# Performance work log

Measured on AMD Instinct MI355X. Metric: run time of the kernel, lower is better.

Reference implementation:

```python
"""Hybrid diffusion / flow-matching backbone block over latent tokens with a context prefix.

Inputs:
  x      (BATCH, SEQ, D_MODEL)      noisy latent tokens, flattened grid of width GRID_W
  c      (BATCH, D_MODEL)           per-sample conditioning (timestep + pooled condition)
  ctx    (BATCH, CTX_LEN, D_MODEL)  context tokens (no grid, no position)
  c_ctx  (D_MODEL,)                 learned constant conditioning vector for context tokens
  per-layer weights stacked along a leading DEPTH axis, plus a final RMSNorm gain.
Output:
  latent stream (BATCH, SEQ, D_MODEL) after DEPTH layers and a final RMSNorm.

Each layer (shared by context and latent tokens):
  adaLN-modulated RMSNorm -> single combined q/k/v projection whose columns are split
  into two parallel head groups:
    A) differential attention (two softmax maps, difference weights values, learned
       lambda, per-head RMSNorm, 2-D axial rotary on latent q/k)
    B) 2-D neighbourhood attention over a clamped min(8,ROWS) x 16 grid window with a
       learned per-head 2-D relative position bias
  latent queries read their latent keys plus ALL context keys in one softmax; context
  queries read context keys only -> concatenation over head groups -> output projection
  -> gated residual; adaLN-modulated RMSNorm -> squared-ReLU MLP -> gated residual.
"""
import math
import jax, jax.numpy as jnp
from jax import lax

D_MODEL = 1024
BATCH = 32
SEQ = 2048
DEPTH = 1

GRID_W = 64
CTX_LEN = 256
HEAD_DIM = 64
MIX_WIDTH = D_MODEL
DIFF_WIDTH = MIX_WIDTH // 2
NA_WIDTH = MIX_WIDTH - DIFF_WIDTH
DIFF_HEADS = DIFF_WIDTH // (2 * HEAD_DIM)
NA_HEADS = NA_WIDTH // HEAD_DIM
NA_KH_MAX = 8
NA_KW = 16
D_FF = 4 * D_MODEL
ROPE_BASE = 10000.0
ROPE_FREQS = HEAD_DIM // 4
Q_BLOCK = 128
EPS = 1e-6
NEG_INF = -1e30


def rmsnorm(x, g):
    xf = x.astype(jnp.float32)
    y = xf * lax.rsqrt(jnp.mean(xf * xf, axis=-1, keepdims=True) + EPS)
    return (y * g.astype(jnp.float32)).astype(x.dtype)


def modulate(h, shift, scale):
    return h * (1.0 + scale) + shift


def adaln_chunks(cond, w_mod_l, b_mod_l):
    mod = jax.nn.silu(cond) @ w_mod_l + b_mod_l
    return jnp.split(mod, 6, axis=-1)


def squared_relu_mlp(h, w1, w2):
    return jnp.square(jax.nn.relu(h @ w1)) @ w2


def axial_rope_tables(rows, cols):
    inv = ROPE_BASE ** (-jnp.arange(ROPE_FREQS, dtype=jnp.float32) / ROPE_FREQS)
    ang = jnp.stack([rows, cols], axis=-1).astype(jnp.float32)[..., None] * inv
    return jnp.cos(ang), jnp.sin(ang)


def apply_axial_rope(x, cos, sin):
    shape = x.shape
    xr = x.reshape(shape[:-1] + (2, 2, ROPE_FREQS))
    bshape = (shape[1],) + (1,) * (x.ndim - 3) + (2, ROPE_FREQS)
    c = cos.reshape(bshape).astype(x.dtype)
    s = sin.reshape(bshape).astype(x.dtype)
    x1 = xr[..., 0, :]
    x2 = xr[..., 1, :]
    out = jnp.stack([x1 * c - x2 * s, x1 * s + x2 * c], axis=-2)
    return out.reshape(shape)


def unpack_q(q):
    B, L = q.shape[:2]
    q_d = q[..., :DIFF_WIDTH].reshape(B, L, DIFF_HEADS, 2, HEAD_DIM)
    q_n = q[..., DIFF_WIDTH:].reshape(B, L, NA_HEADS, HEAD_DIM)
    return q_d, q_n


def unpack_kv(kv):
    B, L = kv.shape[:2]
    k_d = kv[..., :DIFF_WIDTH].reshape(B, L, DIFF_HEADS, 2, HEAD_DIM)
    k_n = kv[..., DIFF_WIDTH:MIX_WIDTH].reshape(B, L, NA_HEADS, HEAD_DIM)
    v_d = kv[..., MIX_WIDTH:MIX_WIDTH + DIFF_WIDTH].reshape(B, L, DIFF_HEADS, 2 * HEAD_DIM)
    v_n = kv[..., MIX_WIDTH + DIFF_WIDTH:].reshape(B, L, NA_HEADS, HEAD_DIM)
    return k_d, k_n, v_d, v_n


def diff_lambda(lq1, lk1, lq2, lk2, lam_init):
    f = jnp.float32
    return (jnp.exp(jnp.sum(lq1.astype(f) * lk1.astype(f)))
            - jnp.exp(jnp.sum(lq2.astype(f) * lk2.astype(f))) + lam_init)


def diff_attend(qi, k, v, lam):
    s = jnp.einsum('bqhid,bkhid->bhiqk', qi, k).astype(jnp.float32) * HEAD_DIM ** -0.5
    p = jax.nn.softmax(s, axis=-1)
    a = p[:, :, 0] - lam * p[:, :, 1]
    return jnp.einsum('bhqk,bkhd->bqhd', a.astype(v.dtype), v)


def diff_head_norm(o, g, lam_init):
    return rmsnorm(o, g) * (1.0 - lam_init)


def diff_attention_latent(q, k, v, k_ctx, v_ctx, lam):
    B, S = q.shape[:2]
    keys = jnp.concatenate([k, k_ctx], axis=1)
    vals = jnp.concatenate([v, v_ctx], axis=1)
    nb = S // Q_BLOCK
    qb = jnp.moveaxis(q.reshape((B, nb, Q_BLOCK) + q.shape[2:]), 1, 0)
    o = lax.map(lambda qi: diff_attend(qi, keys, vals, lam), qb)
    return jnp.moveaxis(o, 0, 1).reshape(B, S, DIFF_HEADS, 2 * HEAD_DIM)


def softmax_attention(q, k, v):
    s = jnp.einsum('bqhd,bkhd->bhqk', q, k).astype(jnp.float32) * HEAD_DIM ** -0.5
    p = jax.nn.softmax(s, axis=-1)
    return jnp.einsum('bhqk,bkhd->bqhd', p.astype(v.dtype), v)


def neighbourhood_attention_latent(q, k, v, k_ctx, v_ctx, rpb):
    B, S, H, dh = q.shape
    rows = S // GRID_W
    kh = min(NA_KH_MAX, rows)
    qg = q.reshape(B, rows, GRID_W, H, dh)
    kg = k.reshape(B, rows, GRID_W, H, dh)
    vg = v.reshape(B, rows, GRID_W, H, dh)
    jq = jnp.arange(GRID_W)
    col_start = jnp.clip(jq - NA_KW // 2, 0, GRID_W - NA_KW)
    in_win = (jq[None, :] >= col_start[:, None]) & (jq[None, :] < col_start[:, None] + NA_KW)
    dc_idx = jnp.clip(jq[None, :] - jq[:, None] + NA_KW - 1, 0, 2 * NA_KW - 2)
    kr = jnp.arange(kh)
    scale = HEAD_DIM ** -0.5

    def row_block(r):
        start = jnp.clip(r - kh // 2, 0, rows - kh)
        q_r = lax.dynamic_index_in_dim(qg, r, axis=1, keepdims=False)
        k_s = lax.dynamic_slice_in_dim(kg, start, kh, axis=1)
        v_s = lax.dynamic_slice_in_dim(vg, start, kh, axis=1)
        s_lat = jnp.einsum('bqhd,bxkhd->bhqxk', q_r, k_s).astype(jnp.float32) * scale
        dr_idx = start + kr - r + NA_KH_MAX - 1
        bias = jnp.transpose(rpb[:, dr_idx][:, :, dc_idx], (0, 2, 1, 3))
        s_lat = jnp.where(in_win[:, None, :], s_lat + bias.astype(jnp.float32), NEG_INF)
        s_lat = s_lat.reshape(B, H, GRID_W, kh * GRID_W)
        s_ctx = jnp.einsum('bqhd,bchd->bhqc', q_r, k_ctx).astype(jnp.float32) * scale
        p = jax.nn.softmax(jnp.concatenate([s_lat, s_ctx], axis=-1), axis=-1).astype(v.dtype)
        n_lat = kh * GRID_W
        o = (jnp.einsum('bhqn,bnhd->bqhd', p[..., :n_lat], v_s.reshape(B, n_lat, H, dh))
             + jnp.einsum('bhqc,bchd->bqhd', p[..., n_lat:], v_ctx))
        return o

    o = lax.map(row_block, jnp.arange(rows))
    return jnp.moveaxis(o, 0, 1).reshape(B, S, H, dh)


def setup_inputs(seed: int = 0) -> dict:
    key = jax.random.key(seed)
    ks = jax.random.split(key, 19)

    def nrm(k, shape, s):
        return s * jax.random.normal(k, shape, jnp.float32)

    return {
        'x': nrm(ks[0], (BATCH, SEQ, D_MODEL), 1.0),
        'c': nrm(ks[1], (BATCH, D_MODEL), 1.0),
        'ctx': nrm(ks[2], (BATCH, CTX_LEN, D_MODEL), 1.0),
        'c_ctx': nrm(ks[3], (D_MODEL,), 1.0),
        'w_mod': nrm(ks[4], (DEPTH, D_MODEL, 6 * D_MODEL), 0.5 * D_MODEL ** -0.5),
        'b_mod': nrm(ks[5], (DEPTH, 6 * D_MODEL), 0.02),
        'norm1_g': 1.0 + nrm(ks[6], (DEPTH, D_MODEL), 0.02),
        'w_in': nrm(ks[7], (DEPTH, D_MODEL, 3 * MIX_WIDTH), D_MODEL ** -0.5),
        'lam_q1': nrm(ks[8], (DEPTH, HEAD_DIM), 0.1),
        'lam_k1': nrm(ks[9], (DEPTH, HEAD_DIM), 0.1),
        'lam_q2': nrm(ks[10], (DEPTH, HEAD_DIM), 0.1),
        'lam_k2': nrm(ks[11], (DEPTH, HEAD_DIM), 0.1),
        'diff_subln_g': 1.0 + nrm(ks[12], (DEPTH, 2 * HEAD_DIM), 0.02),
        'na_rpb': nrm(ks[13], (DEPTH, NA_HEADS, 2 * NA_KH_MAX - 1, 2 * NA_KW - 1), 0.1),
        'w_out': nrm(ks[14], (DEPTH, MIX_WIDTH, D_MODEL), MIX_WIDTH ** -0.5),
        'norm2_g': 1.0 + nrm(ks[15], (DEPTH, D_MODEL), 0.02),
        'w_fc1': nrm(ks[16], (DEPTH, D_MODEL, D_FF), D_MODEL ** -0.5),
        'w_fc2': nrm(ks[17], (DEPTH, D_FF, D_MODEL), D_FF ** -0.5),
        'final_g': 1.0 + nrm(ks[18], (D_MODEL,), 0.02),
    }


def reference(x, c, ctx, c_ctx, w_mod, b_mod, norm1_g, w_in, lam_q1, lam_k1, lam_q2, lam_k2,
              diff_subln_g, na_rpb, w_out, norm2_g, w_fc1, w_fc2, final_g):
    B, S, _ = x.shape
    pos = jnp.arange(S)
    cos, sin = axial_rope_tables(pos // GRID_W, pos % GRID_W)
    for l in range(DEPTH):
        lam_init = 0.8 - 0.6 * math.exp(-0.3 * l)
        lam = diff_lambda(lam_q1[l], lam_k1[l], lam_q2[l], lam_k2[l], lam_init)
        sh_a, sc_a, g_a, sh_m, sc_m, g_m = [m[:, None, :] for m in adaln_chunks(c, w_mod[l], b_mod[l])]
        csh_a, csc_a, cg_a, csh_m, csc_m, cg_m = adaln_chunks(c_ctx, w_mod[l], b_mod[l])

        h = modulate(rmsnorm(x, norm1_g[l]), sh_a, sc_a)
        hc = modulate(rmsnorm(ctx, norm1_g[l]), csh_a, csc_a)
        proj = h @ w_in[l]
        q_d, q_n = unpack_q(proj[..., :MIX_WIDTH])
        k_d, k_n, v_d, v_n = unpack_kv(proj[..., MIX_WIDTH:])
        kc_d, kc_n, vc_d, vc_n = unpack_kv(hc @ w_in[l, :, MIX_WIDTH:])
        q_d = apply_axial_rope(q_d, cos, sin)
        k_d = apply_axial_rope(k_d, cos, sin)
        o_d = diff_head_norm(diff_attention_latent(q_d, k_d, v_d, kc_d, vc_d, lam),
                             diff_subln_g[l], lam_init)
        o_n = neighbourhood_attention_latent(q_n, k_n, v_n, kc_n, vc_n, na_rpb[l])
        mixed = jnp.concatenate([o_d.reshape(B, S, DIFF_WIDTH), o_n.reshape(B, S, NA_WIDTH)], axis=-1)

        if l < DEPTH - 1:
            qc_d, qc_n = unpack_q(hc @ w_in[l, :, :MIX_WIDTH])
            oc_d = diff_head_norm(diff_attend(qc_d, kc_d, vc_d, lam), diff_subln_g[l], lam_init)
            oc_n = softmax_attention(qc_n, kc_n, vc_n)
            mixed_c = jnp.concatenate([oc_d.reshape(B, CTX_LEN, DIFF_WIDTH),
                                       oc_n.reshape(B, CTX_LEN, NA_WIDTH)], axis=-1)
            ctx = ctx + cg_a * (mixed_c @ w_out[l])
            hc2 = modulate(rmsnorm(ctx, norm2_g[l]), csh_m, csc_m)
            ctx = ctx + cg_m * squared_relu_mlp(hc2, w_fc1[l], w_fc2[l])

        x = x + g_a * (mixed @ w_out[l])
        h2 = modulate(rmsnorm(x, norm2_g[l]), sh_m, sc_m)
        x = x + g_m * squared_relu_mlp(h2, w_fc1[l], w_fc2[l])
    return rmsnorm(x, final_g)
```

## Files before the change

kernel.hip:

```cpp
#include <hip/hip_runtime.h>
#include <hip/hip_cooperative_groups.h>
#include <cstdio>
#include <cstdint>

namespace cg = cooperative_groups;
typedef unsigned short bf16_t;
typedef float f32x4 __attribute__((ext_vector_type(4)));
typedef float f32x2 __attribute__((ext_vector_type(2)));
typedef unsigned u32x4 __attribute__((ext_vector_type(4)));
typedef unsigned u32x2 __attribute__((ext_vector_type(2)));
typedef __bf16 bf16x2_t __attribute__((ext_vector_type(2)));

constexpr int NB = 32, SEQ = 2048, DM = 1024, CTX = 256, FF = 4096, NQKV = 3072, NKVC = 2048;
constexpr int MLAT = NB * SEQ, MCTX = NB * CTX, MALL = MLAT + MCTX;
constexpr int MODN = 6 * DM;
constexpr float EPS = 1e-6f;
constexpr float LOG2E = 1.4426950408889634f;
constexpr float C2 = 0.125f * LOG2E;
constexpr float LAM_INIT = 0.2f;
constexpr float NEGBIG = -1e30f;

constexpr size_t MiB = 1u << 20;
constexpr size_t WS_CTL = 0;
constexpr size_t WS_MOD = 1 * MiB;
constexpr size_t WS_BIAS1 = 2 * MiB;
constexpr size_t WS_ROPE = 3 * MiB;
constexpr size_t WS_LAM = 3 * MiB + 65536;
constexpr size_t WS_ZERO_BYTES = 3 * MiB;
constexpr size_t WS_SSQ1 = 4 * MiB;
constexpr size_t WS_SSQ2 = 8 * MiB;
constexpr size_t WS_WIN = 12 * MiB;
constexpr size_t WS_WOUT = 18 * MiB;
constexpr size_t WS_W1 = 20 * MiB;
constexpr size_t WS_W2 = 28 * MiB;
constexpr size_t WS_KVC = 36 * MiB;
constexpr size_t WS_A2 = 84 * MiB;
constexpr size_t WS_MIX = 212 * MiB;
constexpr size_t WS_A1 = 340 * MiB;
constexpr size_t WS_QKV = 484 * MiB;
constexpr size_t WS_HID = 340 * MiB;
constexpr size_t WS_END = 868 * MiB;

struct Params {
    const float *x, *c, *ctx, *c_ctx, *w_mod, *b_mod, *norm1_g, *w_in, *lam_q1, *lam_k1, *lam_q2, *lam_k2, *subln_g, *rpb, *w_out, *norm2_g, *w_fc1, *w_fc2, *final_g;
    float* out; unsigned char* ws;
};

__device__ __forceinline__ unsigned pk2(float lo, float hi) { f32x2 v = {lo, hi}; bf16x2_t b = __builtin_convertvector(v, bf16x2_t); return __builtin_bit_cast(unsigned, b); }
__device__ __forceinline__ float bf_lo(unsigned w) { return __uint_as_float(w << 16); }
__device__ __forceinline__ float bf_hi(unsigned w) { return __uint_as_float(w & 0xffff0000u); }
__device__ __forceinline__ float bf2f(bf16_t v) { return __uint_as_float(((unsigned)v) << 16); }
__device__ __forceinline__ float wave_sum(float v) {
#pragma unroll
    for (int o = 1; o < 64; o <<= 1) v += __shfl_xor(v, o);
    return v;
}
__device__ __forceinline__ float wave_max(float v) {
#pragma unroll
    for (int o = 1; o < 64; o <<= 1) v = fmaxf(v, __shfl_xor(v, o));
    return v;
}
__host__ __device__ __forceinline__ int win_src_col(int n) {
    const bool perm = (n < 512) || (n >= 1024 && n < 1536);
    if (!perm) return n;
    const int nd = n & 63, base = n - nd, i = nd >> 1, par = nd & 1;
    const int old = (i < 16 ? i : 32 + (i - 16)) + 16 * par;
    return base + old;
}

template <bool PERMW>
__device__ __forceinline__ void transpose_item(const float* __restrict__ W, int K, int N, bf16_t* __restrict__ WT, float* scr, int item, int lane) {
    const int nblk = N / 32, kb = item / nblk, nb = item % nblk, k0 = 64 * kb, n0 = 32 * nb;
    const int nsrc = PERMW ? win_src_col(n0 + (lane & 31)) : (n0 + (lane & 31));
#pragma unroll 8
    for (int i = 0; i < 32; ++i) { const int kk = 2 * i + (lane >> 5); scr[kk * 33 + (lane & 31)] = W[(size_t)(k0 + kk) * N + nsrc]; }
    __builtin_amdgcn_s_waitcnt(0xC07F); asm volatile("" ::: "memory");
    const int c = lane & 7;
#pragma unroll
    for (int j = 0; j < 4; ++j) { const int n = (lane >> 3) + 8 * j; const float* s = scr + (8 * c) * 33 + n;
        u32x4 o; o.x = pk2(s[0 * 33], s[1 * 33]); o.y = pk2(s[2 * 33], s[3 * 33]); o.z = pk2(s[4 * 33], s[5 * 33]); o.w = pk2(s[6 * 33], s[7 * 33]);
        *(u32x4*)(WT + (size_t)(n0 + n) * K + k0 + 8 * c) = o; }
    __builtin_amdgcn_s_waitcnt(0xC07F); asm volatile("" ::: "memory");
}
template <int NR, bool SILU>
__device__ __forceinline__ void small_mm_task(const float* __restrict__ src, size_t src_stride, const float* __restrict__ last_row, const float* __restrict__ W, int N,
                                              int k0, int n0, float* out, size_t out_stride, const float* __restrict__ bias, float* scr, int lane) {
#pragma unroll
    for (int r = 0; r < NR; ++r) {
        const float* sr = (last_row && r == NR - 1) ? last_row : src + (size_t)r * src_stride;
        float v = sr[k0 + lane];
        if (SILU) v = v / (1.0f + __expf(-v));
        scr[r * 64 + lane] = v;
    }
    __builtin_amdgcn_s_waitcnt(0xC07F); asm volatile("" ::: "memory");
    float acc[NR];
#pragma unroll
    for (int r = 0; r < NR; ++r) acc[r] = 0.f;
#pragma unroll 1
    for (int kk = 0; kk < 64; kk += 4) {
        const float w0 = W[(size_t)(k0 + kk + 0) * N + n0 + lane], w1 = W[(size_t)(k0 + kk + 1) * N + n0 + lane];
        const float w2 = W[(size_t)(k0 + kk + 2) * N + n0 + lane], w3 = W[(size_t)(k0 + kk + 3) * N + n0 + lane];
#pragma unroll
        for (int r = 0; r < NR; ++r) { const f32x4 s = *(const f32x4*)(scr + r * 64 + kk); acc[r] += s.x * w0 + s.y * w1 + s.z * w2 + s.w * w3; }
    }
    const float bv = (bias && k0 == 0) ? bias[n0 + lane] : 0.f;
#pragma unroll
    for (int r = 0; r < NR; ++r) atomicAdd(out + (size_t)r * out_stride + n0 + lane, acc[r] + bv);
    __builtin_amdgcn_s_waitcnt(0xC07F); asm volatile("" ::: "memory");
}

__device__ __forceinline__ void phase_prep_a(const Params& p, float* scr  , int gw, int NGW, int lane) {
    unsigned char* ws = p.ws;
    constexpr int T_MOD = (MODN / 64) * (DM / 64);
    constexpr int I_IN = (DM / 64) * (NQKV / 32), I_OUT = (DM / 64) * (DM / 32), I_1 = (DM / 64) * (FF / 32), I_2 = (FF / 64) * (DM / 32);
    constexpr int T_ALL = T_MOD + I_IN + I_OUT + I_1 + I_2 + 17;
    for (int t = gw; t < T_ALL; t += NGW) {
        int r = t;
        if (r < T_MOD) { const int nb = r % (MODN / 64), kc = r / (MODN / 64);
            small_mm_task<33, true>(p.c, DM, p.c_ctx, p.w_mod, MODN, kc * 64, nb * 64, (float*)(ws + WS_MOD), MODN, p.b_mod, scr, lane); continue; }
        r -= T_MOD;
        if (r < I_IN) { transpose_item<true>(p.w_in, DM, NQKV, (bf16_t*)(ws + WS_WIN), scr, r, lane); continue; } r -= I_IN;
        if (r < I_OUT) { transpose_item<false>(p.w_out, DM, DM, (bf16_t*)(ws + WS_WOUT), scr, r, lane); continue; } r -= I_OUT;
        if (r < I_1) { transpose_item<false>(p.w_fc1, DM, FF, (bf16_t*)(ws + WS_W1), scr, r, lane); continue; } r -= I_1;
        if (r < I_2) { transpose_item<false>(p.w_fc2, FF, DM, (bf16_t*)(ws + WS_W2), scr, r, lane); continue; } r -= I_2;
        if (r < 16) {
            const int pos = 4 * r + (lane >> 4), f = lane & 15;
            const float inv = powf(10000.0f, -(float)f / 16.0f);
            const float ang = (float)pos * inv;
            float* T = (float*)(ws + WS_ROPE) + (pos * 16 + f) * 2;
            T[0] = cosf(ang); T[1] = sinf(ang);
        } else {
            const float a = wave_sum(p.lam_q1[lane] * p.lam_k1[lane]), b = wave_sum(p.lam_q2[lane] * p.lam_k2[lane]);
            if (lane == 0) *(float*)(ws + WS_LAM) = expf(a) - expf(b) + LAM_INIT;
        }
    }
}
__device__ __forceinline__ void phase_prep_b(const Params& p, float* scr, int gw, int NGW, int lane) {
    unsigned char* ws = p.ws;
    const float* mod = (const float*)(ws + WS_MOD);
    constexpr int T_B1 = (FF / 64) * (DM / 64);
    for (int t = gw; t < T_B1; t += NGW) { const int nb = t % (FF / 64), kc = t / (FF / 64);
        small_mm_task<32, false>(mod + 3 * DM, MODN, nullptr, p.w_fc1, FF, kc * 64, nb * 64, (float*)(ws + WS_BIAS1), FF, nullptr, scr, lane); }
    bf16_t* A1 = (bf16_t*)(ws + WS_A1);
    for (int row = gw; row < MALL; row += NGW) {
        const float* xr; const float* mrow;
        if (row < MLAT) { xr = p.x + (size_t)row * DM; mrow = mod + (size_t)(row >> 11) * MODN; }
        else { xr = p.ctx + (size_t)(row - MLAT) * DM; mrow = mod + (size_t)32 * MODN; }
        f32x4 v[4]; float ss = 0.f;
#pragma unroll
        for (int j = 0; j < 4; ++j) { v[j] = *((const f32x4*)xr + lane + 64 * j); ss += (v[j].x * v[j].x + v[j].y * v[j].y) + (v[j].z * v[j].z + v[j].w * v[j].w); }
        const float rstd = rsqrtf(wave_sum(ss) * (1.0f / DM) + EPS);
#pragma unroll
        for (int j = 0; j < 4; ++j) {
            const int col = 4 * lane + 256 * j;
            const f32x4 g = *(const f32x4*)(p.norm1_g + col), sh = *(const f32x4*)(mrow + col), sc = *(const f32x4*)(mrow + DM + col);
            const f32x4 h = (v[j] * rstd) * g * (sc + 1.0f) + sh;
            u32x2 o; o.x = pk2(h.x, h.y); o.y = pk2(h.z, h.w);
            *(u32x2*)(A1 + (size_t)row * DM + col) = o;
        }
    }
}
struct E_QKV {
    static constexpr bool SSQ = false;
    bf16_t* qkv; bf16_t* kvc; const float* rope;
    struct Col {};
    __device__ __forceinline__ float rowval(int) const { return 0.f; }
    __device__ __forceinline__ Col col_prep(int, int) const { return Col{}; }
    __device__ __forceinline__ float epi8(int row, int col0, const Col&, const float (&a)[8], float) const {
        float v[8];
#pragma unroll
        for (int j = 0; j < 8; ++j) v[j] = a[j];
        if (row < MLAT) {
            const bool rope_cols = (col0 < 512) || (col0 >= 1024 && col0 < 1536);
            if (rope_cols) {
                const int s = row & (SEQ - 1), gr = s >> 6, gc = s & 63;
                const int i0 = (col0 & 63) >> 1, pos = (i0 >= 16) ? gc : gr, f0 = i0 & 15;
                const f32x4* T = (const f32x4*)(rope + (pos * 16 + f0) * 2);
                const f32x4 t0 = T[0], t1 = T[1];
                const float cs[4] = {t0.x, t0.z, t1.x, t1.z}, sn[4] = {t0.y, t0.w, t1.y, t1.w};
#pragma unroll
                for (int q = 0; q < 4; ++q) { const float x1 = v[2 * q], x2 = v[2 * q + 1]; v[2 * q] = x1 * cs[q] - x2 * sn[q]; v[2 * q + 1] = x1 * sn[q] + x2 * cs[q]; }
            }
            if (col0 < 1024) {
#pragma unroll
                for (int j = 0; j < 8; ++j) v[j] *= C2;
            }
            u32x4 o; o.x = pk2(v[0], v[1]); o.y = pk2(v[2], v[3]); o.z = pk2(v[4], v[5]); o.w = pk2(v[6], v[7]);
            *(u32x4*)(qkv + (size_t)row * NQKV + col0) = o;
        } else if (col0 >= 1024) {
            u32x4 o; o.x = pk2(v[0], v[1]); o.y = pk2(v[2], v[3]); o.z = pk2(v[4], v[5]); o.w = pk2(v[6], v[7]);
            *(u32x4*)(kvc + (size_t)(row - MLAT) * NKVC + (col0 - 1024)) = o;
        }
        return 0.f;
    }
};
struct E_OUT {
    static constexpr bool SSQ = true;
    const float* x; float* x1; bf16_t* a2; const float* mod; const float* g2;
    struct Col { float ga[8], gm[8]; };
    __device__ __forceinline__ float rowval(int) const { return 0.f; }
    __device__ __forceinline__ Col col_prep(int b, int col0) const {
        Col c; const float* m = mod + (size_t)b * MODN;
#pragma unroll
        for (int j = 0; j < 8; ++j) { c.ga[j] = m[2 * DM + col0 + j]; c.gm[j] = g2[col0 + j] * (1.0f + m[4 * DM + col0 + j]); }
        return c;
    }
    __device__ __forceinline__ float epi8(int row, int col0, const Col& c, const float (&a)[8], float) const {
        const size_t off = (size_t)row * DM + col0;
        const f32x4 x0 = *(const f32x4*)(x + off), x4 = *(const f32x4*)(x + off + 4);
        float v[8] = {x0.x, x0.y, x0.z, x0.w, x4.x, x4.y, x4.z, x4.w}; float ss = 0.f;
#pragma unroll
        for (int j = 0; j < 8; ++j) { v[j] += c.ga[j] * a[j]; ss += v[j] * v[j]; }
        *(f32x4*)(x1 + off) = (f32x4){v[0], v[1], v[2], v[3]}; *(f32x4*)(x1 + off + 4) = (f32x4){v[4], v[5], v[6], v[7]};
        u32x4 o; o.x = pk2(v[0] * c.gm[0], v[1] * c.gm[1]); o.y = pk2(v[2] * c.gm[2], v[3] * c.gm[3]); o.z = pk2(v[4] * c.gm[4], v[5] * c.gm[5]); o.w = pk2(v[6] * c.gm[6], v[7] * c.gm[7]);
        *(u32x4*)(a2 + off) = o;
        return ss;
    }
};
struct E_FC1 {
    static constexpr bool SSQ = false;
    const float* ssq1; const float* bias1; bf16_t* hid;
    struct Col { float bs[8]; };
    __device__ __forceinline__ float rowval(int row) const {
        const f32x4* s = (const f32x4*)(ssq1 + (size_t)row * 16); const f32x4 a = s[0], b = s[1], c = s[2], d = s[3];
        const float t = ((a.x + a.y) + (a.z + a.w)) + ((b.x + b.y) + (b.z + b.w)) + ((c.x + c.y) + (c.z + c.w)) + ((d.x + d.y) + (d.z + d.w));
        return rsqrtf(t * (1.0f / DM) + EPS);
    }
    __device__ __forceinline__ Col col_prep(int b, int col0) const { Col c;
#pragma unroll
        for (int j = 0; j < 8; ++j) c.bs[j] = bias1[(size_t)b * FF + col0 + j];
        return c; }
    __device__ __forceinline__ float epi8(int row, int col0, const Col& c, const float (&a)[8], float rv) const {
        float v[8];
#pragma unroll
        for (int j = 0; j < 8; ++j) { const float z = fmaxf(rv * a[j] + c.bs[j], 0.f); v[j] = z * z; }
        u32x4 o; o.x = pk2(v[0], v[1]); o.y = pk2(v[2], v[3]); o.z = pk2(v[4], v[5]); o.w = pk2(v[6], v[7]);
        *(u32x4*)(hid + (size_t)row * FF + col0) = o;
        return 0.f;
    }
};
struct E_FC2 {
    static constexpr bool SSQ = true;
    float* xio; const float* mod;
    struct Col { float gm[8]; };
    __device__ __forceinline__ float rowval(int) const { return 0.f; }
    __device__ __forceinline__ Col col_prep(int b, int col0) const { Col c; const float* m = mod + (size_t)b * MODN + 5 * DM + col0;
#pragma unroll
        for (int j = 0; j < 8; ++j) c.gm[j] = m[j];
        return c; }
    __device__ __forceinline__ float epi8(int row, int col0, const Col& c, const float (&a)[8], float) const {
        const size_t off = (size_t)row * DM + col0;
        const f32x4 x0 = *(const f32x4*)(xio + off), x4 = *(const f32x4*)(xio + off + 4);
        float v[8] = {x0.x, x0.y, x0.z, x0.w, x4.x, x4.y, x4.z, x4.w}; float ss = 0.f;
#pragma unroll
        for (int j = 0; j < 8; ++j) { v[j] += c.gm[j] * a[j]; ss += v[j] * v[j]; }
        *(f32x4*)(xio + off) = (f32x4){v[0], v[1], v[2], v[3]}; *(f32x4*)(xio + off + 4) = (f32x4){v[4], v[5], v[6], v[7]};
        return ss;
    }
};

__device__ __forceinline__ int opaque_tid() { int t = threadIdx.x; asm volatile("" : "+v"(t)); return t; }
namespace pg8 {
#define PG8_LAS __attribute__((address_space(3)))
typedef unsigned short bf16_t;
typedef short bf16x8 __attribute__((ext_vector_type(8)));
typedef float f32x4 __attribute__((ext_vector_type(4)));
typedef unsigned u32x4 __attribute__((ext_vector_type(4)));
constexpr int BM = 256, BK = 64, HALF = 128, HTB = HALF * BK * 2  , STAGE_BYTES = 8 * HTB, NXCD = 8, WGM = 8;

__host__ __device__ __forceinline__ int lds_byte(int r, int c) { const int st = (r >> 4) * 2 + (c >> 5), rr = r & 15, cc = c & 31, ob = rr * 64 + cc * 2; return st * 1024 + (ob ^ (((ob >> 9) & 1) << 5)); }
__host__ __device__ __forceinline__ void stage_rc(int b, int& R, int& C) { const int st = b / 1024, sb = b % 1024, swz = sb ^ (((sb >> 9) & 1) << 5); R = (st >> 1) * 16 + swz / 64; C = (st & 1) * 32 + (swz % 64) / 2; }
__host__ __device__ __forceinline__ int perm32(int rho) { const int n = rho >> 4, i = rho & 15; return 8 * (i >> 2) + 4 * n + (i & 3); }

struct Unit { int pm, pn; };
struct Gemm { const bf16_t* A; const bf16_t* Bt; int M, N, K; };

struct StaticOrder {
    int nM, nN, nwg, G, c;
    __host__ __device__ void init(int M, int N, int G_, int c_) { nM = M / BM; nN = N / BM; nwg = nM * nN; G = G_; c = c_; }
    __host__ __device__ bool next(int i, Unit& u) const {
        const long L = (long)i * G + c; if (L >= nwg) return false;
        int wgid = (int)L; { const int q = nwg / NXCD, r = nwg % NXCD, xcd = wgid % NXCD, off = wgid / NXCD; wgid = (xcd < r ? xcd * (q + 1) : r * (q + 1) + (xcd - r) * q) + off; }
        const int nig = WGM * nN, gid = wgid / nig, fm = gid * WGM, gsz = (nM - fm) < WGM ? (nM - fm) : WGM;
        u.pm = fm + ((wgid % nig) % gsz); u.pn = (wgid % nig) / gsz; return true;
    }
    __device__ __forceinline__ void a_ready(const Unit&) const {}
    __device__ __forceinline__ void done(const Unit&) const {}
};


template <class Epi, class Sched, bool ALIGN_EPI = false, bool SP2 = false>
__device__ __forceinline__ void gemm_phase(PG8_LAS unsigned char* lds, const Gemm g, const Sched& S, const Epi& E) {
    const int tid = opaque_tid(), wid = __builtin_amdgcn_readfirstlane(tid >> 6), lane = tid & 63, wr = wid >> 2, wc = wid & 3, fr = lane & 15, fq = lane >> 4;
    const int K = g.K, nt = K / BK;
    unsigned voffA[2], voffB[2];
#pragma unroll
    for (int i = 0; i < 2; ++i) { int R, C; stage_rc(tid * 16 + i * 8192, R, C); const int Rb = Epi::PERM ? ((R & ~31) + perm32(R & 31)) : R;
        voffA[i] = (unsigned)(R * K + C) * 2u; voffB[i] = (unsigned)(Rb * K + C) * 2u; }
    const size_t kstep = (size_t)(BK * 2);
    const size_t hstep = (size_t)HALF * K * 2;
    const size_t tstep = 2 * hstep;
    const unsigned ldsw = (unsigned)wid * 1024u;
    const int aoff = lds_byte(wr * 64 + fr, fq * 8), boff = lds_byte(wc * 32 + fr, fq * 8);
#define PG8_SA(b, h) (((b) * 2 + (h)) * HTB)
#define PG8_SB(b, h) ((4 + (b) * 2 + (h)) * HTB)
#define PG8_STAGE(bufoff, gbase, voff) do { _Pragma("unroll") for (int _i = 0; _i < 2; ++_i) \
        __builtin_amdgcn_global_load_lds((const unsigned*)((const char*)(gbase) + (voff)[_i]), (PG8_LAS unsigned*)(lds + (bufoff) + ldsw + _i * 8192), 16, 0, 0); } while (0)
#define PG8_LDA(dst, b, h) do { _Pragma("unroll") for (int m = 0; m < 4; ++m) _Pragma("unroll") for (int k = 0; k < 2; ++k) dst[m][k] = *(const PG8_LAS bf16x8*)(lds + PG8_SA(b, h) + aoff + m * 2048 + k * 1024); } while (0)
#define PG8_LDB(dst, b, h) do { _Pragma("unroll") for (int n = 0; n < 2; ++n) _Pragma("unroll") for (int k = 0; k < 2; ++k) dst[n][k] = *(const PG8_LAS bf16x8*)(lds + PG8_SB(b, h) + boff + n * 2048 + k * 1024); } while (0)
#define PG8_MMA(ai, bj, At, Bt) do { __builtin_amdgcn_s_setprio(1); _Pragma("unroll") for (int m = 0; m < 4; ++m) _Pragma("unroll") for (int n = 0; n < 2; ++n) _Pragma("unroll") for (int k = 0; k < 2; ++k) \
        acc[ai][bj][m][n] = __builtin_amdgcn_mfma_f32_16x16x32_bf16(Bt[n][k], At[m][k], acc[ai][bj][m][n], 0, 0, 0); __builtin_amdgcn_s_setprio(0); } while (0)
#define PG8_WAIT_V(n) asm volatile("s_waitcnt vmcnt(" #n ")" ::: "memory")
#define PG8_WAIT_L(n) asm volatile("s_waitcnt lgkmcnt(" #n ")" ::: "memory")
#define PG8_BAR __builtin_amdgcn_s_barrier()
#define PG8_SCHED __builtin_amdgcn_sched_barrier(0)
    Unit cur, nxt; int ui = 0;
    if (!S.next(0, cur)) return;
    f32x4 acc[2][2][4][2];
#pragma unroll
    for (int a = 0; a < 2; ++a)
#pragma unroll
        for (int b = 0; b < 2; ++b)
#pragma unroll
            for (int m = 0; m < 4; ++m)
#pragma unroll
                for (int n = 0; n < 2; ++n) acc[a][b][m][n] = (f32x4){0.f, 0.f, 0.f, 0.f};
    bf16x8 At[4][2], B0[2][2], B1[2][2];
    const char* cA = (const char*)g.A + (size_t)cur.pm * tstep; const char* cB = (const char*)g.Bt + (size_t)cur.pn * tstep;
    S.a_ready(cur);
    if constexpr (SP2) {
        PG8_STAGE(PG8_SB(0, 0), cB, voffB); PG8_STAGE(PG8_SB(0, 1), cB + hstep, voffB); PG8_STAGE(PG8_SA(0, 0), cA, voffA); PG8_STAGE(PG8_SA(0, 1), cA + hstep, voffA);
        if (wr == 1) PG8_BAR;
        PG8_WAIT_V(2); PG8_BAR;
        PG8_STAGE(PG8_SB(1, 0), cB + kstep, voffB); PG8_STAGE(PG8_SA(1, 0), cA + kstep, voffA); PG8_STAGE(PG8_SB(1, 1), cB + hstep + kstep, voffB);
        PG8_WAIT_V(6); PG8_BAR;
    } else {
        PG8_STAGE(PG8_SB(0, 0), cB, voffB); PG8_STAGE(PG8_SA(0, 0), cA, voffA); PG8_STAGE(PG8_SB(0, 1), cB + hstep, voffB); PG8_STAGE(PG8_SA(0, 1), cA + hstep, voffA);
        if (wr == 1) PG8_BAR;
        PG8_WAIT_V(4); PG8_BAR;
        PG8_STAGE(PG8_SB(1, 0), cB + kstep, voffB); PG8_STAGE(PG8_SA(1, 0), cA + kstep, voffA); PG8_STAGE(PG8_SB(1, 1), cB + hstep + kstep, voffB);
        PG8_WAIT_V(6); PG8_BAR;
    }
    for (;;) {
        const bool has_next = S.next(ui + 1, nxt);
        const char* nA = has_next ? (const char*)g.A + (size_t)nxt.pm * tstep : cA; const char* nB = has_next ? (const char*)g.Bt + (size_t)nxt.pn * tstep : cB;
        for (int t = 0; t < nt; t += 2) {
            const bool last = (t == nt - 2);
            const char* a1 = cA + (size_t)(t + 1) * kstep;
            const char* a2 = last ? nA : cA + (size_t)(t + 2) * kstep; const char* b2 = last ? nB : cB + (size_t)(t + 2) * kstep;
            const char* a3 = a2 + kstep; const char* b3 = b2 + kstep;
            if (last && has_next) S.a_ready(nxt);
            if constexpr (SP2) {
            PG8_LDB(B0, 0, 0); PG8_LDB(B1, 0, 1); PG8_SCHED; PG8_LDA(At, 0, 0); PG8_STAGE(PG8_SA(1, 1), a1 + hstep, voffA);
            PG8_WAIT_V(8); PG8_WAIT_L(0); PG8_BAR; PG8_MMA(0, 0, At, B0); PG8_MMA(0, 1, At, B1); PG8_BAR; PG8_SCHED;
            PG8_LDA(At, 0, 1); PG8_STAGE(PG8_SB(0, 0), b2, voffB); PG8_STAGE(PG8_SB(0, 1), b2 + hstep, voffB); PG8_STAGE(PG8_SA(0, 0), a2, voffA);
            PG8_WAIT_V(8); PG8_WAIT_L(0); PG8_BAR; PG8_MMA(1, 0, At, B0); PG8_MMA(1, 1, At, B1); PG8_BAR; PG8_SCHED;
            PG8_LDB(B0, 1, 0); PG8_LDB(B1, 1, 1); PG8_SCHED; PG8_LDA(At, 1, 0); PG8_STAGE(PG8_SA(0, 1), a2 + hstep, voffA);
            PG8_WAIT_V(8); PG8_WAIT_L(0); PG8_BAR; PG8_MMA(0, 0, At, B0); PG8_MMA(0, 1, At, B1); PG8_BAR; PG8_SCHED;
            PG8_LDA(At, 1, 1); PG8_STAGE(PG8_SB(1, 0), b3, voffB); PG8_STAGE(PG8_SB(1, 1), b3 + hstep, voffB); PG8_STAGE(PG8_SA(1, 0), a3, voffA);
            PG8_WAIT_V(8); PG8_WAIT_L(0); PG8_BAR; PG8_MMA(1, 0, At, B0); PG8_MMA(1, 1, At, B1); PG8_BAR; PG8_SCHED;
            } else {
            PG8_LDB(B0, 0, 0); PG8_SCHED; PG8_LDA(At, 0, 0); PG8_STAGE(PG8_SA(1, 1), a1 + hstep, voffA);
            PG8_WAIT_L(8); PG8_BAR; PG8_WAIT_L(0); PG8_MMA(0, 0, At, B0); PG8_BAR; PG8_SCHED;
            PG8_LDB(B1, 0, 1); PG8_STAGE(PG8_SB(0, 0), b2, voffB);
            PG8_BAR; PG8_WAIT_L(0); PG8_MMA(0, 1, At, B1); PG8_BAR;
            PG8_LDA(At, 0, 1); PG8_STAGE(PG8_SA(0, 0), a2, voffA);
            PG8_BAR; PG8_WAIT_L(0); PG8_MMA(1, 0, At, B0); PG8_BAR; PG8_SCHED;
            PG8_STAGE(PG8_SB(0, 1), b2 + hstep, voffB);
            PG8_WAIT_V(6); PG8_BAR; PG8_MMA(1, 1, At, B1); PG8_BAR;
            PG8_LDB(B0, 1, 0); PG8_SCHED; PG8_LDA(At, 1, 0); PG8_STAGE(PG8_SA(0, 1), a2 + hstep, voffA);
            PG8_WAIT_L(8); PG8_BAR; PG8_WAIT_L(0); PG8_MMA(0, 0, At, B0); PG8_BAR; PG8_SCHED;
            PG8_LDB(B1, 1, 1); PG8_STAGE(PG8_SB(1, 0), b3, voffB);
            PG8_BAR; PG8_WAIT_L(0); PG8_MMA(0, 1, At, B1); PG8_BAR;
            PG8_LDA(At, 1, 1); PG8_STAGE(PG8_SA(1, 0), a3, voffA);
            PG8_BAR; PG8_WAIT_L(0); PG8_MMA(1, 0, At, B0); PG8_BAR; PG8_SCHED;
            PG8_STAGE(PG8_SB(1, 1), b3 + hstep, voffB);
            PG8_WAIT_V(6); PG8_BAR; PG8_MMA(1, 1, At, B1); PG8_BAR;
            }
        }
        if constexpr (ALIGN_EPI) { if (wr == 0) PG8_BAR; }
        if constexpr (!Epi::AFTER_DRAIN) { E(acc, cur, wr, wc, fr, fq); S.done(cur); }
        if (!has_next) break;
#pragma unroll
        for (int a = 0; a < 2; ++a)
#pragma unroll
            for (int b = 0; b < 2; ++b)
#pragma unroll
                for (int m = 0; m < 4; ++m)
#pragma unroll
                    for (int n = 0; n < 2; ++n) acc[a][b][m][n] = (f32x4){0.f, 0.f, 0.f, 0.f};
        cur = nxt; cA = nA; cB = nB; ++ui;
        if constexpr (ALIGN_EPI) { if (wr == 1) PG8_BAR; }
    }
    PG8_WAIT_V(0);
    if constexpr (!ALIGN_EPI) { if (wr == 0) PG8_BAR; }
    PG8_BAR;
    if constexpr (Epi::AFTER_DRAIN) { E.fused(acc, cur, wr, wc, fr, fq, lds, wid, lane); S.done(cur); }
#undef PG8_SA
#undef PG8_SB
#undef PG8_STAGE
#undef PG8_LDA
#undef PG8_LDB
#undef PG8_MMA
#undef PG8_WAIT_V
#undef PG8_WAIT_L
#undef PG8_BAR
#undef PG8_SCHED
}
}


#define LAS __attribute__((address_space(3)))
template <class E8> struct EpiWrap {
    static constexpr bool PERM = true, AFTER_DRAIN = false;
    E8 e; float* ssq;
    __device__ __forceinline__ void operator()(const pg8::f32x4 (&acc)[2][2][4][2], const pg8::Unit& u, int wr, int wc, int fr, int fq) const {
        const int rowb = u.pm * 256 + wr * 64 + fr;
        const int b = (u.pm < 256) ? (u.pm >> 3) : 0;
        float rv[2][4], ss[2][4];
#pragma unroll
        for (int ai = 0; ai < 2; ++ai)
#pragma unroll
            for (int m = 0; m < 4; ++m) { rv[ai][m] = e.rowval(rowb + ai * 128 + m * 16); ss[ai][m] = 0.f; }
#pragma unroll
        for (int bj = 0; bj < 2; ++bj) {
            const int col0 = u.pn * 256 + bj * 128 + wc * 32 + 8 * fq;
            const typename E8::Col cc = e.col_prep(b, col0);
#pragma unroll
            for (int ai = 0; ai < 2; ++ai)
#pragma unroll
                for (int m = 0; m < 4; ++m) {
                    const pg8::f32x4 v0 = acc[ai][bj][m][0], v1 = acc[ai][bj][m][1];
                    const float a[8] = {v0[0], v0[1], v0[2], v0[3], v1[0], v1[1], v1[2], v1[3]};
                    ss[ai][m] += e.epi8(rowb + ai * 128 + m * 16, col0, cc, a, rv[ai][m]);
                    if (m & 1) asm volatile("" ::: "memory");
                }
        }
        if (E8::SSQ) {
#pragma unroll
            for (int ai = 0; ai < 2; ++ai)
#pragma unroll
                for (int m = 0; m < 4; ++m) { float s = ss[ai][m]; s += __shfl_xor(s, 16); s += __shfl_xor(s, 32);
                    if (fq == 0) ssq[(size_t)(rowb + ai * 128 + m * 16) * 16 + u.pn * 4 + wc] = s; }
        }
    }
};
struct QkvOrder {
    pg8::StaticOrder base; int G, c;
    __device__ __forceinline__ void init(int G_, int c_) { base.init(MLAT, NQKV, G_, c_); G = G_; c = c_; }
    __device__ __forceinline__ bool next(int i, pg8::Unit& u) const {
        if (base.next(i, u)) return true;
        const long L = (long)i * G + c - base.nwg; if (L < 0 || L >= 256) return false;
        const int id = (int)L, w = (id & 7) * 32 + (id >> 3);
        u.pm = 256 + (w >> 3); u.pn = 4 + (w & 7); return true;
    }
    __device__ __forceinline__ void a_ready(const pg8::Unit&) const {}
    __device__ __forceinline__ void done(const pg8::Unit&) const {}
};
__device__ __forceinline__ void phase_qkv(const Params& p, LAS unsigned char* lds) {
    unsigned char* ws = p.ws;
    pg8::Gemm g{(const bf16_t*)(ws + WS_A1), (const bf16_t*)(ws + WS_WIN), MALL, NQKV, DM};
    QkvOrder S; S.init((int)gridDim.x, (int)blockIdx.x);
    EpiWrap<E_QKV> E{{(bf16_t*)(ws + WS_QKV), (bf16_t*)(ws + WS_KVC), (const float*)(ws + WS_ROPE)}, nullptr};
    pg8::gemm_phase<EpiWrap<E_QKV>, QkvOrder, true, true>(lds, g, S, E);
}
__device__ __forceinline__ void phase_outproj(const Params& p, LAS unsigned char* lds) {
    unsigned char* ws = p.ws;
    pg8::Gemm g{(const bf16_t*)(ws + WS_MIX), (const bf16_t*)(ws + WS_WOUT), MLAT, DM, DM};
    pg8::StaticOrder S; S.init(MLAT, DM, (int)gridDim.x, (int)blockIdx.x);
    EpiWrap<E_OUT> E{{p.x, p.out, (bf16_t*)(ws + WS_A2), (const float*)(ws + WS_MOD), p.norm2_g}, (float*)(ws + WS_SSQ1)};
    pg8::gemm_phase<EpiWrap<E_OUT>, pg8::StaticOrder, true, true>(lds, g, S, E);
}
__device__ __forceinline__ void phase_fc1(const Params& p, LAS unsigned char* lds) {
    unsigned char* ws = p.ws;
    pg8::Gemm g{(const bf16_t*)(ws + WS_A2), (const bf16_t*)(ws + WS_W1), MLAT, FF, DM};
    pg8::StaticOrder S; S.init(MLAT, FF, (int)gridDim.x, (int)blockIdx.x);
    EpiWrap<E_FC1> E{{(const float*)(ws + WS_SSQ1), (const float*)(ws + WS_BIAS1), (bf16_t*)(ws + WS_HID)}, nullptr};
    pg8::gemm_phase<EpiWrap<E_FC1>, pg8::StaticOrder, true, true>(lds, g, S, E);
}
__device__ __forceinline__ void phase_fc2(const Params& p, LAS unsigned char* lds) {
    unsigned char* ws = p.ws;
    pg8::Gemm g{(const bf16_t*)(ws + WS_HID), (const bf16_t*)(ws + WS_W2), MLAT, DM, FF};
    pg8::StaticOrder S; S.init(MLAT, DM, (int)gridDim.x, (int)blockIdx.x);
    EpiWrap<E_FC2> E{{p.out, (const float*)(ws + WS_MOD)}, (float*)(ws + WS_SSQ2)};
    pg8::gemm_phase<EpiWrap<E_FC2>, pg8::StaticOrder, true, true>(lds, g, S, E);
}
constexpr int LDS_BYTES = 147456;

namespace att {
typedef short bf16x8 __attribute__((ext_vector_type(8)));
typedef short s16x4 __attribute__((ext_vector_type(4)));
typedef short v4i16_t __attribute__((ext_vector_type(4)));
typedef float f32x16 __attribute__((ext_vector_type(16)));
constexpr int RING_BUF = 32768;
constexpr int OFF_STAGE = 0;
constexpr int OFF_WSF = 135168;
constexpr int OFF_RPB = 137216;
constexpr float THR = 8.0f;
__device__ __forceinline__ int crow(int r, int hi) { return (r & 3) + 8 * (r >> 2) + 4 * hi; }
__device__ __forceinline__ s16x4 vtr(LAS const unsigned char* p) { return __builtin_bit_cast(s16x4, __builtin_amdgcn_ds_read_tr16_b64_v4i16((LAS v4i16_t*)p)); }
struct TileSrc { const bf16_t* k; const bf16_t* v; int pitch; };
template <int NP> struct Stage { u32x4 kreg[NP], vreg[NP]; };
template <int NP> __device__ __forceinline__ void stage_load(Stage<NP>& s, const TileSrc& src, int tid) {
#pragma unroll
    for (int i = 0; i < NP; ++i) { const int p = tid + 512 * i, key = p & 63, c = p >> 6;
        s.kreg[i] = *(const u32x4*)(src.k + (size_t)key * src.pitch + c * 8);
        const int kv = (c & 3) * 16 + ((p & 63) >> 2);
        s.vreg[i] = *(const u32x4*)(src.v + (size_t)kv * src.pitch + (c >> 2) * 32 + (p & 3) * 8); }
}
template <int NP> __device__ __forceinline__ void stage_write(const Stage<NP>& s, LAS unsigned char* buf, int tid) {
#pragma unroll
    for (int i = 0; i < NP; ++i) { const int p = tid + 512 * i;
        *(LAS u32x4*)(buf + p * 16) = s.kreg[i];
        *(LAS u32x4*)(buf + NP * 8192 + p * 16) = s.vreg[i]; }
}
template <int NC> struct WaveState { f32x16 o[NC]; float m, l; bf16x8 qr[4]; };
__device__ __forceinline__ void qkt(f32x16& p0, f32x16& p1, LAS const unsigned char* kslot, const bf16x8 (&qr)[4], int r32, int hi) {
    LAS const unsigned char* kb = kslot + hi * 1024 + r32 * 16;
#pragma unroll
    for (int d0 = 0; d0 < 4; ++d0) {
        const bf16x8 b0 = *(LAS const bf16x8*)(kb + d0 * 2048), b1 = *(LAS const bf16x8*)(kb + d0 * 2048 + 512);
        p0 = __builtin_amdgcn_mfma_f32_32x32x16_bf16(b0, qr[d0], p0, 0, 0, 0);
        p1 = __builtin_amdgcn_mfma_f32_32x32x16_bf16(b1, qr[d0], p1, 0, 0, 0);
    }
}
template <int NC> __device__ __forceinline__ void softmax_pv(f32x16& p0, f32x16& p1, WaveState<NC>& st, LAS const unsigned char* vl, LAS float* wsf, int r32, int hi) {
    float mx = fmaxf(p0[0], p1[0]);
#pragma unroll
    for (int r = 1; r < 16; ++r) mx = fmaxf(mx, fmaxf(p0[r], p1[r]));
    mx = fmaxf(mx, __shfl_xor(mx, 32));
    if (__any(mx > st.m + THR)) {
        const float mn = fmaxf(st.m, mx), alpha = __builtin_amdgcn_exp2f(st.m - mn);
        st.m = mn; st.l *= alpha;
        if (hi == 0) wsf[r32] = alpha;
#pragma unroll
        for (int r = 0; r < 16; ++r) { const float a = wsf[crow(r, hi)];
#pragma unroll
            for (int c = 0; c < NC; ++c) st.o[c][r] *= a; }
    }
    float rs = 0.f;
#pragma unroll
    for (int r = 0; r < 16; ++r) { p0[r] = __builtin_amdgcn_exp2f(p0[r] - st.m); p1[r] = __builtin_amdgcn_exp2f(p1[r] - st.m); rs += p0[r] + p1[r]; }
    st.l += rs;
    u32x4 pw[4];
#pragma unroll
    for (int i = 0; i < 4; ++i) { pw[0][i] = pk2(p0[2 * i], p0[2 * i + 1]); pw[1][i] = pk2(p0[8 + 2 * i], p0[9 + 2 * i]); pw[2][i] = pk2(p1[2 * i], p1[2 * i + 1]); pw[3][i] = pk2(p1[8 + 2 * i], p1[9 + 2 * i]); }
#pragma unroll
    for (int c = 0; c < NC; ++c)
#pragma unroll
        for (int s = 0; s < 4; ++s) {
            const s16x4 lo = vtr(vl + c * 4096 + s * 1024), hv = vtr(vl + c * 4096 + s * 1024 + 512);
            const bf16x8 vf = {lo[0], lo[1], lo[2], lo[3], hv[0], hv[1], hv[2], hv[3]};
            st.o[c] = __builtin_amdgcn_mfma_f32_32x32x16_bf16(__builtin_bit_cast(bf16x8, pw[s]), vf, st.o[c], 0, 0, 0);
        }
}
template <int NC> __device__ __forceinline__ void state_init(WaveState<NC>& st, const bf16_t* qrow) {
#pragma unroll
    for (int d0 = 0; d0 < 4; ++d0) st.qr[d0] = *(const bf16x8*)(qrow + 16 * d0);
#pragma unroll
    for (int c = 0; c < NC; ++c)
#pragma unroll
        for (int r = 0; r < 16; ++r) st.o[c][r] = 0.f;
    st.m = NEGBIG; st.l = 0.f;
}

__device__ __forceinline__ void diff_unit(const Params& p, LAS unsigned char* lds, const int tid, int b, int h, int qb, float lam) {
    const int lane = tid & 63, r32 = lane & 31, hi = lane >> 5, wid = __builtin_amdgcn_readfirstlane(tid >> 6), rg = wid & 3, map = wid >> 2;
    const bf16_t* qkv = (const bf16_t*)(p.ws + WS_QKV); const bf16_t* kvc = (const bf16_t*)(p.ws + WS_KVC); bf16_t* mix = (bf16_t*)(p.ws + WS_MIX);
    LAS float* wsf = (LAS float*)(lds + OFF_WSF) + wid * 64;
    const int lanebase = (4 * hi + ((lane & 15) >> 2)) * 64 + ((lane >> 4) & 1) * 32 + (lane & 3) * 8;
    WaveState<4> st;
    state_init<4>(st, qkv + (size_t)(b * SEQ + qb * 128 + rg * 32 + r32) * NQKV + 128 * h + 64 * map + 8 * hi);
    auto tile_src = [&](int t) -> TileSrc {
        if (t < 32) { const bf16_t* base = qkv + (size_t)(b * SEQ + t * 64) * NQKV; return TileSrc{base + 1024 + 128 * h, base + 2048 + 128 * h, NQKV}; }
        const bf16_t* base = kvc + (size_t)(b * CTX + (t - 32) * 64) * NKVC; return TileSrc{base + 128 * h, base + 1024 + 128 * h, NKVC}; };
    Stage<2> sg;
    stage_load<2>(sg, tile_src(0), tid); stage_write<2>(sg, lds, tid);
    __syncthreads();
    for (int t = 0; t < 36; ++t) {
        LAS unsigned char* cur = lds + (t & 1) * RING_BUF;
        if (t + 1 < 36) stage_load<2>(sg, tile_src(t + 1), tid);
        f32x16 p0, p1;
#pragma unroll
        for (int r = 0; r < 16; ++r) { p0[r] = 0.f; p1[r] = 0.f; }
        qkt(p0, p1, cur + map * 8192, st.qr, r32, hi);
        softmax_pv<4>(p0, p1, st, cur + 16384 + lanebase, wsf, r32, hi);
        if (t + 1 < 36) stage_write<2>(sg, lds + ((t + 1) & 1) * RING_BUF, tid);
        __syncthreads();
    }
    {   float lt = st.l + __shfl_xor(st.l, 32);
        if (hi == 0) wsf[r32] = 1.0f / lt;
        LAS float* stg = (LAS float*)(lds + OFF_STAGE);
#pragma unroll
        for (int r = 0; r < 16; ++r) { const float inv = wsf[crow(r, hi)]; const int R = map * 128 + rg * 32 + crow(r, hi);
#pragma unroll
            for (int c = 0; c < 4; ++c) stg[R * 132 + 32 * c + r32] = st.o[c][r] * inv; }
        __syncthreads();
        const int row = tid >> 2, part = tid & 3;
        float o[32]; float ss = 0.f;
#pragma unroll
        for (int i = 0; i < 8; ++i) { const f32x4 a = *(LAS const f32x4*)(stg + row * 132 + part * 32 + 4 * i), bb = *(LAS const f32x4*)(stg + (128 + row) * 132 + part * 32 + 4 * i);
#pragma unroll
            for (int e = 0; e < 4; ++e) { const float v = a[e] - lam * bb[e]; o[4 * i + e] = v; ss += v * v; } }
        ss += __shfl_xor(ss, 1); ss += __shfl_xor(ss, 2);
        const float rstd = rsqrtf(ss * (1.0f / 128.0f) + EPS) * (1.0f - LAM_INIT);
        bf16_t* dst = mix + (size_t)(b * SEQ + qb * 128 + row) * DM + 128 * h + part * 32;
#pragma unroll
        for (int i = 0; i < 4; ++i) { const f32x4 g0 = *(const f32x4*)(p.subln_g + part * 32 + 8 * i), g1 = *(const f32x4*)(p.subln_g + part * 32 + 8 * i + 4);
            u32x4 w; w.x = pk2(o[8 * i] * rstd * g0.x, o[8 * i + 1] * rstd * g0.y); w.y = pk2(o[8 * i + 2] * rstd * g0.z, o[8 * i + 3] * rstd * g0.w);
            w.z = pk2(o[8 * i + 4] * rstd * g1.x, o[8 * i + 5] * rstd * g1.y); w.w = pk2(o[8 * i + 6] * rstd * g1.z, o[8 * i + 7] * rstd * g1.w);
            *(u32x4*)(dst + 8 * i) = w; }
        __syncthreads();
    }
}
__device__ __forceinline__ void na_unit(const Params& p, LAS unsigned char* lds, const int tid, int b, int hh, int rg4) {
    const int lane = tid & 63, r32 = lane & 31, hi = lane >> 5, wid = __builtin_amdgcn_readfirstlane(tid >> 6);
    const bf16_t* qkv = (const bf16_t*)(p.ws + WS_QKV); const bf16_t* kvc = (const bf16_t*)(p.ws + WS_KVC); bf16_t* mix = (bf16_t*)(p.ws + WS_MIX);
    LAS float* wsf = (LAS float*)(lds + OFF_WSF) + wid * 64;
    LAS float* rpbL = (LAS float*)(lds + OFF_RPB);
    const int lanebase = (4 * hi + ((lane & 15) >> 2)) * 64 + ((lane >> 4) & 1) * 32 + (lane & 3) * 8;
    const int gr = 4 * rg4 + (wid >> 1), chh = wid & 1, jq = 32 * chh + r32;
    const int start = min(max(gr - 4, 0), 24), cs = min(max(jq - 8, 0), 48);
    const int kr_lo = min(max(4 * rg4 - 4, 0), 24), kr_hi = min(max(4 * rg4 - 1, 0), 24) + 7, nlat = kr_hi - kr_lo + 1, nt = nlat + 4;
    if (tid < 465) rpbL[tid] = p.rpb[hh * 465 + tid] * LOG2E;
    WaveState<2> st;
    state_init<2>(st, qkv + (size_t)(b * SEQ + gr * 64 + jq) * NQKV + 512 + 64 * hh + 8 * hi);
    auto tile_src = [&](int t) -> TileSrc {
        if (t < nlat) { const bf16_t* base = qkv + (size_t)(b * SEQ + (kr_lo + t) * 64) * NQKV; return TileSrc{base + 1536 + 64 * hh, base + 2560 + 64 * hh, NQKV}; }
        const bf16_t* base = kvc + (size_t)(b * CTX + (t - nlat) * 64) * NKVC; return TileSrc{base + 512 + 64 * hh, base + 1536 + 64 * hh, NKVC}; };
    Stage<1> sg;
    stage_load<1>(sg, tile_src(0), tid); stage_write<1>(sg, lds, tid);
    __syncthreads();
    for (int t = 0; t < nt; ++t) {
        LAS unsigned char* cur = lds + (t & 1) * RING_BUF;
        if (t + 1 < nt) stage_load<1>(sg, tile_src(t + 1), tid);
        const int kr = kr_lo + t;
        const bool lat = t < nlat;
        const bool active = !lat || (kr >= start && kr < start + 8);
        if (active) {
            f32x16 p0, p1;
#pragma unroll
            for (int r = 0; r < 16; ++r) { p0[r] = 0.f; p1[r] = 0.f; }
            qkt(p0, p1, cur, st.qr, r32, hi);
            if (lat) {
                const int dbase = (kr - gr + 7) * 31 + 15 - jq;
#pragma unroll
                for (int r = 0; r < 16; ++r) {
                    const int jk0 = crow(r, hi), jk1 = jk0 + 32;
                    const bool v0 = (jk0 >= cs) && (jk0 < cs + 16), v1 = (jk1 >= cs) && (jk1 < cs + 16);
                    const float b0 = rpbL[v0 ? dbase + jk0 : 0], b1 = rpbL[v1 ? dbase + jk1 : 0];
                    p0[r] = v0 ? p0[r] + b0 : NEGBIG; p1[r] = v1 ? p1[r] + b1 : NEGBIG;
                }
            }
            softmax_pv<2>(p0, p1, st, cur + 8192 + lanebase, wsf, r32, hi);
        }
        if (t + 1 < nt) stage_write<1>(sg, lds + ((t + 1) & 1) * RING_BUF, tid);
        __syncthreads();
    }
    {   float lt = st.l + __shfl_xor(st.l, 32);
        if (hi == 0) wsf[r32] = 1.0f / lt;
        LAS float* stg = (LAS float*)(lds + OFF_STAGE) + wid * (32 * 68);
#pragma unroll
        for (int r = 0; r < 16; ++r) { const float inv = wsf[crow(r, hi)];
#pragma unroll
            for (int c = 0; c < 2; ++c) stg[crow(r, hi) * 68 + 32 * c + r32] = st.o[c][r] * inv; }
        const int row = lane >> 1, half = lane & 1;
        bf16_t* dst = mix + (size_t)(b * SEQ + gr * 64 + 32 * chh + row) * DM + 512 + 64 * hh + half * 32;
#pragma unroll
        for (int i = 0; i < 4; ++i) { const f32x4 a = *(LAS const f32x4*)(stg + row * 68 + half * 32 + 8 * i), c4 = *(LAS const f32x4*)(stg + row * 68 + half * 32 + 8 * i + 4);
            u32x4 w; w.x = pk2(a.x, a.y); w.y = pk2(a.z, a.w); w.z = pk2(c4.x, c4.y); w.w = pk2(c4.z, c4.w);
            *(u32x4*)(dst + 8 * i) = w; }
        __syncthreads();
    }
}
}
__device__ __forceinline__ void phase_attn(const Params& p, LAS unsigned char* lds) {
    const int G = (int)gridDim.x, bx = (int)blockIdx.x, vcu = (G % 8 == 0) ? (bx % 8) * (G / 8) + bx / 8 : bx;
    const float lam = *(const float*)(p.ws + WS_LAM);
    const int tid = opaque_tid();
    for (int u = vcu; u < 2048; u += G) att::diff_unit(p, lds, tid, u >> 6, (u >> 4) & 3, u & 15, lam);
    for (int u = vcu; u < 2048; u += G) att::na_unit(p, lds, tid, u >> 6, (u >> 3) & 7, u & 7);
}

__device__ __forceinline__ void phase_final(const Params& p, int gw, int NGW, int lane) {
    const float* ssq2 = (const float*)(p.ws + WS_SSQ2);
    for (int row = gw; row < MLAT; row += NGW) {
        const float sv = (lane < 16) ? ssq2[(size_t)row * 16 + lane] : 0.f;
        const float rstd = rsqrtf(wave_sum(sv) * (1.0f / DM) + EPS);
        float* o = p.out + (size_t)row * DM;
#pragma unroll
        for (int j = 0; j < 4; ++j) { const int col = 4 * lane + 256 * j; const f32x4 v = *(const f32x4*)(o + col), g = *(const f32x4*)(p.final_g + col); *(f32x4*)(o + col) = v * rstd * g; }
    }
}

#ifndef PHASE_MASK
#define PHASE_MASK 255
#endif
typedef const Params __attribute__((address_space(4))) CParams;
__device__ __forceinline__ Params kparams() {
#if defined(__HIP_DEVICE_COMPILE__)
    CParams* k = (CParams*)__builtin_amdgcn_kernarg_segment_ptr(); asm volatile("" : "+s"(k)); return *k;
#else
    return Params{};
#endif
}
#define PH_IDS const int tid_ = opaque_tid(), wid = tid_ >> 6, lane = tid_ & 63, gw = blockIdx.x * 8 + wid, NGW = gridDim.x * 8
__global__ __launch_bounds__(512, 2) void k_mega(Params p_unused) {
    extern __shared__ __attribute__((aligned(16))) unsigned char lds[];
    cg::grid_group grid = cg::this_grid();
    if (PHASE_MASK & 1) { const Params p = kparams(); PH_IDS; phase_prep_a(p, (float*)lds + wid * 2112, gw, NGW, lane); }
    grid.sync();
    if (PHASE_MASK & 2) { const Params p = kparams(); PH_IDS; phase_prep_b(p, (float*)lds + wid * 2112, gw, NGW, lane); }
    grid.sync();
    if (PHASE_MASK & 4) { const Params p = kparams(); phase_qkv(p, (LAS unsigned char*)lds); }
    grid.sync();
    if (PHASE_MASK & 8) { const Params p = kparams(); phase_attn(p, (LAS unsigned char*)lds); }
    grid.sync();
    if (PHASE_MASK & 16) { const Params p = kparams(); phase_outproj(p, (LAS unsigned char*)lds); }
    grid.sync();
    if (PHASE_MASK & 32) { const Params p = kparams(); phase_fc1(p, (LAS unsigned char*)lds); }
    grid.sync();
    if (PHASE_MASK & 64) { const Params p = kparams(); phase_fc2(p, (LAS unsigned char*)lds); }
    grid.sync();
    if (PHASE_MASK & 128) { const Params p = kparams(); PH_IDS; phase_final(p, gw, NGW, lane); }
}

extern "C" void kernel_launch(void* const* d_in, const int* in_sizes, int n_in, void* d_out, int out_size, void* d_ws, size_t ws_size, hipStream_t stream) {
    if (n_in != 19 || in_sizes[0] != MLAT * DM || out_size != MLAT * DM || ws_size < WS_END) {
        fprintf(stderr, "kernel_launch: unexpected shapes: n_in %d in0 %d out %d ws %zu (need %zu)\n", n_in, n_in > 0 ? in_sizes[0] : -1, out_size, ws_size, (size_t)WS_END);
        return;
    }
    Params p{};
    const float** pf = (const float**)&p;
    for (int i = 0; i < 19; ++i) pf[i] = (const float*)d_in[i];
    p.out = (float*)d_out; p.ws = (unsigned char*)d_ws;
    unsigned char* ws = p.ws;
    static int grid_blocks = 0;
    if (grid_blocks == 0) {
        int dev = 0, cus = 0, per_cu = 0;
        (void)hipGetDevice(&dev);
        (void)hipDeviceGetAttribute(&cus, hipDeviceAttributeMultiprocessorCount, dev);
        (void)hipFuncSetAttribute((const void*)k_mega, hipFuncAttributeMaxDynamicSharedMemorySize, LDS_BYTES);
        (void)hipOccupancyMaxActiveBlocksPerMultiprocessor(&per_cu, (const void*)k_mega, 512, LDS_BYTES);
        if (per_cu < 1) { fprintf(stderr, "kernel_launch: occupancy query reports %d blocks per CU\n", per_cu); per_cu = 1; }
        grid_blocks = cus;
        (void)hipGetLastError();
    }
    (void)hipMemsetAsync(ws, 0, WS_ZERO_BYTES, stream);
    void* args[] = {&p};
    hipError_t e = hipLaunchCooperativeKernel((const void*)k_mega, dim3(grid_blocks), dim3(512), args, LDS_BYTES, stream);
    if (e != hipSuccess) fprintf(stderr, "kernel_launch: cooperative launch failed: %s (grid %d)\n", hipGetErrorString(e), grid_blocks);
}
```

Baseline: 3.083 ms.

## Replace grid syncs with XCD-hierarchical barrier and restructure GEMM epilogues

Replaces most cooperative grid.sync calls with a custom two-level barrier that first counts blocks per XCD and then across XCDs using agent-scope atomics. GEMM epilogues now batch their residual/rope global loads ahead of the math, stage rope tables and per-tile FC1 rstd/bias in LDS (loaded asynchronously via global_load_lds), and precompute FC1 row rstd in a new small phase. Neighbourhood attention output indexing is also reworked, and repeat/probe hooks are added for timing individual phases. The custom barrier risks hangs or timeouts, and the extra rstd phase adds another barrier.

```diff
diff --git a/kernel.hip b/kernel.hip
--- a/kernel.hip
+++ b/kernel.hip
@@ -29,6 +29,7 @@
 constexpr size_t WS_ZERO_BYTES = 3 * MiB;
 constexpr size_t WS_SSQ1 = 4 * MiB;
 constexpr size_t WS_SSQ2 = 8 * MiB;
+constexpr size_t WS_RSTD1 = 3 * MiB + 131072;
 constexpr size_t WS_WIN = 12 * MiB;
 constexpr size_t WS_WOUT = 18 * MiB;
 constexpr size_t WS_W1 = 20 * MiB;
@@ -160,24 +161,33 @@
         }
     }
 }
+#define LAS __attribute__((address_space(3)))
+constexpr int LDS_SPARE = 131072;
 struct E_QKV {
-    static constexpr bool SSQ = false;
-    bf16_t* qkv; bf16_t* kvc; const float* rope;
+    static constexpr bool SSQ = false; static constexpr int PB = 4;
+    bf16_t* qkv; bf16_t* kvc; LAS const float* rope;
     struct Col {};
-    __device__ __forceinline__ float rowval(int) const { return 0.f; }
-    __device__ __forceinline__ Col col_prep(int, int) const { return Col{}; }
-    __device__ __forceinline__ float epi8(int row, int col0, const Col&, const float (&a)[8], float) const {
+    struct Pre { f32x4 t0, t1; };
+    template <class U> __device__ __forceinline__ float rowval(const U&, int) const { return 0.f; }
+    template <class U> __device__ __forceinline__ Col col_prep(const U&, int, int) const { return Col{}; }
+    __device__ __forceinline__ static bool rope_cols(int col0) { return (col0 < 512) || (col0 >= 1024 && col0 < 1536); }
+    __device__ __forceinline__ Pre preload(int row, int col0) const {
+        Pre pr; pr.t0 = (f32x4){1.f, 0.f, 1.f, 0.f}; pr.t1 = pr.t0;
+        if (row < MLAT && rope_cols(col0)) {
+            const int s = row & (SEQ - 1), gr = s >> 6, gc = s & 63;
+            const int i0 = (col0 & 63) >> 1, pos = (i0 >= 16) ? gc : gr, f0 = i0 & 15;
+            LAS const f32x4* T = (LAS const f32x4*)(rope + (pos * 16 + f0) * 2);
+            pr.t0 = T[0]; pr.t1 = T[1];
+        }
+        return pr;
+    }
+    __device__ __forceinline__ float epi8(int row, int col0, const Col&, const float (&a)[8], float, const Pre& pr) const {
         float v[8];
 #pragma unroll
         for (int j = 0; j < 8; ++j) v[j] = a[j];
         if (row < MLAT) {
-            const bool rope_cols = (col0 < 512) || (col0 >= 1024 && col0 < 1536);
-            if (rope_cols) {
-                const int s = row & (SEQ - 1), gr = s >> 6, gc = s & 63;
-                const int i0 = (col0 & 63) >> 1, pos = (i0 >= 16) ? gc : gr, f0 = i0 & 15;
-                const f32x4* T = (const f32x4*)(rope + (pos * 16 + f0) * 2);
-                const f32x4 t0 = T[0], t1 = T[1];
-                const float cs[4] = {t0.x, t0.z, t1.x, t1.z}, sn[4] = {t0.y, t0.w, t1.y, t1.w};
+            if (rope_cols(col0)) {
+                const float cs[4] = {pr.t0.x, pr.t0.z, pr.t1.x, pr.t1.z}, sn[4] = {pr.t0.y, pr.t0.w, pr.t1.y, pr.t1.w};
 #pragma unroll
                 for (int q = 0; q < 4; ++q) { const float x1 = v[2 * q], x2 = v[2 * q + 1]; v[2 * q] = x1 * cs[q] - x2 * sn[q]; v[2 * q + 1] = x1 * sn[q] + x2 * cs[q]; }
             }
@@ -195,67 +205,61 @@
     }
 };
 struct E_OUT {
-    static constexpr bool SSQ = true;
+    static constexpr bool SSQ = true; static constexpr int PB = 2;
     const float* x; float* x1; bf16_t* a2; const float* mod; const float* g2;
-    struct Col { float ga[8], gm[8]; };
-    __device__ __forceinline__ float rowval(int) const { return 0.f; }
-    __device__ __forceinline__ Col col_prep(int b, int col0) const {
-        Col c; const float* m = mod + (size_t)b * MODN;
-#pragma unroll
-        for (int j = 0; j < 8; ++j) { c.ga[j] = m[2 * DM + col0 + j]; c.gm[j] = g2[col0 + j] * (1.0f + m[4 * DM + col0 + j]); }
+    struct Col { f32x4 ga0, ga1, gm0, gm1; };
+    struct Pre { f32x4 x0, x4; };
+    template <class U> __device__ __forceinline__ float rowval(const U&, int) const { return 0.f; }
+    template <class U> __device__ __forceinline__ Col col_prep(const U&, int b, int col0) const {
+        Col c; const float* m = mod + (size_t)b * MODN + col0;
+        c.ga0 = *(const f32x4*)(m + 2 * DM); c.ga1 = *(const f32x4*)(m + 2 * DM + 4);
+        c.gm0 = *(const f32x4*)(g2 + col0) * (*(const f32x4*)(m + 4 * DM) + 1.0f); c.gm1 = *(const f32x4*)(g2 + col0 + 4) * (*(const f32x4*)(m + 4 * DM + 4) + 1.0f);
         return c;
     }
-    __device__ __forceinline__ float epi8(int row, int col0, const Col& c, const float (&a)[8], float) const {
+    __device__ __forceinline__ Pre preload(int row, int col0) const { const size_t off = (size_t)row * DM + col0; Pre pr; pr.x0 = *(const f32x4*)(x + off); pr.x4 = *(const f32x4*)(x + off + 4); return pr; }
+    __device__ __forceinline__ float epi8(int row, int col0, const Col& c, const float (&a)[8], float, const Pre& pr) const {
         const size_t off = (size_t)row * DM + col0;
-        const f32x4 x0 = *(const f32x4*)(x + off), x4 = *(const f32x4*)(x + off + 4);
-        float v[8] = {x0.x, x0.y, x0.z, x0.w, x4.x, x4.y, x4.z, x4.w}; float ss = 0.f;
-#pragma unroll
-        for (int j = 0; j < 8; ++j) { v[j] += c.ga[j] * a[j]; ss += v[j] * v[j]; }
-        *(f32x4*)(x1 + off) = (f32x4){v[0], v[1], v[2], v[3]}; *(f32x4*)(x1 + off + 4) = (f32x4){v[4], v[5], v[6], v[7]};
-        u32x4 o; o.x = pk2(v[0] * c.gm[0], v[1] * c.gm[1]); o.y = pk2(v[2] * c.gm[2], v[3] * c.gm[3]); o.z = pk2(v[4] * c.gm[4], v[5] * c.gm[5]); o.w = pk2(v[6] * c.gm[6], v[7] * c.gm[7]);
+        const f32x4 v0 = pr.x0 + c.ga0 * (f32x4){a[0], a[1], a[2], a[3]}, v1 = pr.x4 + c.ga1 * (f32x4){a[4], a[5], a[6], a[7]};
+        *(f32x4*)(x1 + off) = v0; *(f32x4*)(x1 + off + 4) = v1;
+        const f32x4 h0 = v0 * c.gm0, h1 = v1 * c.gm1;
+        u32x4 o; o.x = pk2(h0.x, h0.y); o.y = pk2(h0.z, h0.w); o.z = pk2(h1.x, h1.y); o.w = pk2(h1.z, h1.w);
         *(u32x4*)(a2 + off) = o;
-        return ss;
+        const f32x4 q = v0 * v0 + v1 * v1;
+        return (q.x + q.y) + (q.z + q.w);
     }
 };
 struct E_FC1 {
-    static constexpr bool SSQ = false;
-    const float* ssq1; const float* bias1; bf16_t* hid;
-    struct Col { float bs[8]; };
-    __device__ __forceinline__ float rowval(int row) const {
-        const f32x4* s = (const f32x4*)(ssq1 + (size_t)row * 16); const f32x4 a = s[0], b = s[1], c = s[2], d = s[3];
-        const float t = ((a.x + a.y) + (a.z + a.w)) + ((b.x + b.y) + (b.z + b.w)) + ((c.x + c.y) + (c.z + c.w)) + ((d.x + d.y) + (d.z + d.w));
-        return rsqrtf(t * (1.0f / DM) + EPS);
-    }
-    __device__ __forceinline__ Col col_prep(int b, int col0) const { Col c;
-#pragma unroll
-        for (int j = 0; j < 8; ++j) c.bs[j] = bias1[(size_t)b * FF + col0 + j];
-        return c; }
-    __device__ __forceinline__ float epi8(int row, int col0, const Col& c, const float (&a)[8], float rv) const {
+    static constexpr bool SSQ = false; static constexpr int PB = 4;
+    LAS const float* tab; bf16_t* hid;
+    struct Col { f32x4 b0, b1; };
+    struct Pre {};
+    __device__ __forceinline__ Pre preload(int, int) const { return Pre{}; }
+    template <class U> __device__ __forceinline__ float rowval(const U& u, int row) const { return tab[u.aux * 512 + (row - u.pm * 256)]; }
+    template <class U> __device__ __forceinline__ Col col_prep(const U& u, int, int col0) const { Col c; LAS const f32x4* t = (LAS const f32x4*)(tab + u.aux * 512 + 256 + (col0 - u.pn * 256)); c.b0 = t[0]; c.b1 = t[1]; return c; }
+    __device__ __forceinline__ float epi8(int row, int col0, const Col& c, const float (&a)[8], float rv, const Pre&) const {
+        const float bs[8] = {c.b0.x, c.b0.y, c.b0.z, c.b0.w, c.b1.x, c.b1.y, c.b1.z, c.b1.w};
         float v[8];
 #pragma unroll
-        for (int j = 0; j < 8; ++j) { const float z = fmaxf(rv * a[j] + c.bs[j], 0.f); v[j] = z * z; }
+        for (int j = 0; j < 8; ++j) { const float z = fmaxf(rv * a[j] + bs[j], 0.f); v[j] = z * z; }
         u32x4 o; o.x = pk2(v[0], v[1]); o.y = pk2(v[2], v[3]); o.z = pk2(v[4], v[5]); o.w = pk2(v[6], v[7]);
         *(u32x4*)(hid + (size_t)row * FF + col0) = o;
         return 0.f;
     }
 };
 struct E_FC2 {
-    static constexpr bool SSQ = true;
+    static constexpr bool SSQ = true; static constexpr int PB = 4;
     float* xio; const float* mod;
-    struct Col { float gm[8]; };
-    __device__ __forceinline__ float rowval(int) const { return 0.f; }
-    __device__ __forceinline__ Col col_prep(int b, int col0) const { Col c; const float* m = mod + (size_t)b * MODN + 5 * DM + col0;
-#pragma unroll
-        for (int j = 0; j < 8; ++j) c.gm[j] = m[j];
-        return c; }
-    __device__ __forceinline__ float epi8(int row, int col0, const Col& c, const float (&a)[8], float) const {
+    struct Col { f32x4 gm0, gm1; };
+    struct Pre { f32x4 x0, x4; };
+    template <class U> __device__ __forceinline__ float rowval(const U&, int) const { return 0.f; }
+    template <class U> __device__ __forceinline__ Col col_prep(const U&, int b, int col0) const { Col c; const float* m = mod + (size_t)b * MODN + 5 * DM + col0; c.gm0 = *(const f32x4*)m; c.gm1 = *(const f32x4*)(m + 4); return c; }
+    __device__ __forceinline__ Pre preload(int row, int col0) const { const size_t off = (size_t)row * DM + col0; Pre pr; pr.x0 = *(const f32x4*)(xio + off); pr.x4 = *(const f32x4*)(xio + off + 4); return pr; }
+    __device__ __forceinline__ float epi8(int row, int col0, const Col& c, const float (&a)[8], float, const Pre& pr) const {
         const size_t off = (size_t)row * DM + col0;
-        const f32x4 x0 = *(const f32x4*)(xio + off), x4 = *(const f32x4*)(xio + off + 4);
-        float v[8] = {x0.x, x0.y, x0.z, x0.w, x4.x, x4.y, x4.z, x4.w}; float ss = 0.f;
-#pragma unroll
-        for (int j = 0; j < 8; ++j) { v[j] += c.gm[j] * a[j]; ss += v[j] * v[j]; }
-        *(f32x4*)(xio + off) = (f32x4){v[0], v[1], v[2], v[3]}; *(f32x4*)(xio + off + 4) = (f32x4){v[4], v[5], v[6], v[7]};
-        return ss;
+        const f32x4 v0 = pr.x0 + c.gm0 * (f32x4){a[0], a[1], a[2], a[3]}, v1 = pr.x4 + c.gm1 * (f32x4){a[4], a[5], a[6], a[7]};
+        *(f32x4*)(xio + off) = v0; *(f32x4*)(xio + off + 4) = v1;
+        const f32x4 q = v0 * v0 + v1 * v1;
+        return (q.x + q.y) + (q.z + q.w);
     }
 };
 
@@ -272,7 +276,7 @@
 __host__ __device__ __forceinline__ void stage_rc(int b, int& R, int& C) { const int st = b / 1024, sb = b % 1024, swz = sb ^ (((sb >> 9) & 1) << 5); R = (st >> 1) * 16 + swz / 64; C = (st & 1) * 32 + (swz % 64) / 2; }
 __host__ __device__ __forceinline__ int perm32(int rho) { const int n = rho >> 4, i = rho & 15; return 8 * (i >> 2) + 4 * n + (i & 3); }
 
-struct Unit { int pm, pn; };
+struct Unit { int pm, pn, aux; };
 struct Gemm { const bf16_t* A; const bf16_t* Bt; int M, N, K; };
 
 struct StaticOrder {
@@ -410,7 +414,6 @@
 }
 
 
-#define LAS __attribute__((address_space(3)))
 template <class E8> struct EpiWrap {
     static constexpr bool PERM = true, AFTER_DRAIN = false;
     E8 e; float* ssq;
@@ -421,19 +424,25 @@
 #pragma unroll
         for (int ai = 0; ai < 2; ++ai)
 #pragma unroll
-            for (int m = 0; m < 4; ++m) { rv[ai][m] = e.rowval(rowb + ai * 128 + m * 16); ss[ai][m] = 0.f; }
+            for (int m = 0; m < 4; ++m) { rv[ai][m] = e.rowval(u, rowb + ai * 128 + m * 16); ss[ai][m] = 0.f; }
 #pragma unroll
         for (int bj = 0; bj < 2; ++bj) {
             const int col0 = u.pn * 256 + bj * 128 + wc * 32 + 8 * fq;
-            const typename E8::Col cc = e.col_prep(b, col0);
+            const typename E8::Col cc = e.col_prep(u, b, col0);
 #pragma unroll
             for (int ai = 0; ai < 2; ++ai)
 #pragma unroll
-                for (int m = 0; m < 4; ++m) {
-                    const pg8::f32x4 v0 = acc[ai][bj][m][0], v1 = acc[ai][bj][m][1];
-                    const float a[8] = {v0[0], v0[1], v0[2], v0[3], v1[0], v1[1], v1[2], v1[3]};
-                    ss[ai][m] += e.epi8(rowb + ai * 128 + m * 16, col0, cc, a, rv[ai][m]);
-                    if (m & 1) asm volatile("" ::: "memory");
+                for (int mb = 0; mb < 4; mb += E8::PB) {
+                    typename E8::Pre pre[E8::PB];
+#pragma unroll
+                    for (int m = 0; m < E8::PB; ++m) pre[m] = e.preload(rowb + ai * 128 + (mb + m) * 16, col0);
+#pragma unroll
+                    for (int m = 0; m < E8::PB; ++m) {
+                        const pg8::f32x4 v0 = acc[ai][bj][mb + m][0], v1 = acc[ai][bj][mb + m][1];
+                        const float a[8] = {v0[0], v0[1], v0[2], v0[3], v1[0], v1[1], v1[2], v1[3]};
+                        ss[ai][mb + m] += e.epi8(rowb + ai * 128 + (mb + m) * 16, col0, cc, a, rv[ai][mb + m], pre[m]);
+                    }
+                    asm volatile("" ::: "memory");
                 }
         }
         if (E8::SSQ) {
@@ -445,10 +454,13 @@
         }
     }
 };
+__device__ __forceinline__ void glds16(const void* gsrc, unsigned lds_dst) { unsigned keep;
+    asm volatile("s_mov_b32 %0, m0\n\ts_mov_b32 m0, %2\n\ts_nop 0\n\tglobal_load_lds_dwordx4 %1, off\n\ts_mov_b32 m0, %0" : "=&s"(keep) : "v"(gsrc), "s"(lds_dst) : "memory"); }
 struct QkvOrder {
     pg8::StaticOrder base; int G, c;
     __device__ __forceinline__ void init(int G_, int c_) { base.init(MLAT, NQKV, G_, c_); G = G_; c = c_; }
     __device__ __forceinline__ bool next(int i, pg8::Unit& u) const {
+        u.aux = 0;
         if (base.next(i, u)) return true;
         const long L = (long)i * G + c - base.nwg; if (L < 0 || L >= 256) return false;
         const int id = (int)L, w = (id & 7) * 32 + (id >> 3);
@@ -461,7 +473,10 @@
     unsigned char* ws = p.ws;
     pg8::Gemm g{(const bf16_t*)(ws + WS_A1), (const bf16_t*)(ws + WS_WIN), MALL, NQKV, DM};
     QkvOrder S; S.init((int)gridDim.x, (int)blockIdx.x);
-    EpiWrap<E_QKV> E{{(bf16_t*)(ws + WS_QKV), (bf16_t*)(ws + WS_KVC), (const float*)(ws + WS_ROPE)}, nullptr};
+    {   const int t = opaque_tid();
+        *(LAS f32x4*)(lds + LDS_SPARE + t * 16) = *(const f32x4*)(ws + WS_ROPE + t * 16);
+        __syncthreads(); }
+    EpiWrap<E_QKV> E{{(bf16_t*)(ws + WS_QKV), (bf16_t*)(ws + WS_KVC), (LAS const float*)(lds + LDS_SPARE)}, nullptr};
     pg8::gemm_phase<EpiWrap<E_QKV>, QkvOrder, true, true>(lds, g, S, E);
 }
 __device__ __forceinline__ void phase_outproj(const Params& p, LAS unsigned char* lds) {
@@ -471,12 +486,30 @@
     EpiWrap<E_OUT> E{{p.x, p.out, (bf16_t*)(ws + WS_A2), (const float*)(ws + WS_MOD), p.norm2_g}, (float*)(ws + WS_SSQ1)};
     pg8::gemm_phase<EpiWrap<E_OUT>, pg8::StaticOrder, true, true>(lds, g, S, E);
 }
+struct Fc1Order {
+    pg8::StaticOrder base; const float* rstd; const float* bias1; unsigned tab_lds;
+    __device__ __forceinline__ bool next(int i, pg8::Unit& u) const { u.aux = i & 1; return base.next(i, u); }
+    __device__ __forceinline__ void a_ready(const pg8::Unit& u) const {
+        const int wid = __builtin_amdgcn_readfirstlane(threadIdx.x >> 6), lane = threadIdx.x & 63;
+        if (wid == 0) glds16(rstd + (size_t)u.pm * 256 + lane * 4, (unsigned)__builtin_amdgcn_readfirstlane(tab_lds + u.aux * 2048));
+        else if (wid == 1) glds16(bias1 + (size_t)(u.pm >> 3) * FF + u.pn * 256 + lane * 4, (unsigned)__builtin_amdgcn_readfirstlane(tab_lds + u.aux * 2048 + 1024));
+    }
+    __device__ __forceinline__ void done(const pg8::Unit&) const {}
+};
+__device__ __forceinline__ void phase_rstd1(const Params& p) {
+    const float* ssq = (const float*)(p.ws + WS_SSQ1); float* rs = (float*)(p.ws + WS_RSTD1);
+    for (int row = blockIdx.x * 512 + opaque_tid(); row < MLAT; row += gridDim.x * 512) {
+        const f32x4* s = (const f32x4*)(ssq + (size_t)row * 16); const f32x4 a = s[0], b = s[1], c = s[2], d = s[3];
+        const float t = ((a.x + a.y) + (a.z + a.w)) + ((b.x + b.y) + (b.z + b.w)) + ((c.x + c.y) + (c.z + c.w)) + ((d.x + d.y) + (d.z + d.w));
+        rs[row] = rsqrtf(t * (1.0f / DM) + EPS);
+    }
+}
 __device__ __forceinline__ void phase_fc1(const Params& p, LAS unsigned char* lds) {
     unsigned char* ws = p.ws;
     pg8::Gemm g{(const bf16_t*)(ws + WS_A2), (const bf16_t*)(ws + WS_W1), MLAT, FF, DM};
-    pg8::StaticOrder S; S.init(MLAT, FF, (int)gridDim.x, (int)blockIdx.x);
-    EpiWrap<E_FC1> E{{(const float*)(ws + WS_SSQ1), (const float*)(ws + WS_BIAS1), (bf16_t*)(ws + WS_HID)}, nullptr};
-    pg8::gemm_phase<EpiWrap<E_FC1>, pg8::StaticOrder, true, true>(lds, g, S, E);
+    Fc1Order S; S.base.init(MLAT, FF, (int)gridDim.x, (int)blockIdx.x); S.rstd = (const float*)(ws + WS_RSTD1); S.bias1 = (const float*)(ws + WS_BIAS1); S.tab_lds = (unsigned)(uintptr_t)(lds + LDS_SPARE);
+    EpiWrap<E_FC1> E{{(LAS const float*)(lds + LDS_SPARE), (bf16_t*)(ws + WS_HID)}, nullptr};
+    pg8::gemm_phase<EpiWrap<E_FC1>, Fc1Order, true, true>(lds, g, S, E);
 }
 __device__ __forceinline__ void phase_fc2(const Params& p, LAS unsigned char* lds) {
     unsigned char* ws = p.ws;
@@ -485,14 +518,34 @@
     EpiWrap<E_FC2> E{{p.out, (const float*)(ws + WS_MOD)}, (float*)(ws + WS_SSQ2)};
     pg8::gemm_phase<EpiWrap<E_FC2>, pg8::StaticOrder, true, true>(lds, g, S, E);
 }
-constexpr int LDS_BYTES = 147456;
+struct EpiNone {
+    static constexpr bool PERM = true, AFTER_DRAIN = false;
+    __device__ __forceinline__ void operator()(const pg8::f32x4 (&acc)[2][2][4][2], const pg8::Unit&, int, int, int, int) const {
+#pragma unroll
+        for (int ai = 0; ai < 2; ++ai)
+#pragma unroll
+            for (int bj = 0; bj < 2; ++bj)
+#pragma unroll
+                for (int m = 0; m < 4; ++m)
+#pragma unroll
+                    for (int n = 0; n < 2; ++n) asm volatile("" :: "v"(acc[ai][bj][m][n]));
+    }
+};
+__device__ __forceinline__ void phase_fc1_noepi(const Params& p, LAS unsigned char* lds) {
+    unsigned char* ws = p.ws;
+    pg8::Gemm g{(const bf16_t*)(ws + WS_A2), (const bf16_t*)(ws + WS_W1), MLAT, FF, DM};
+    pg8::StaticOrder S; S.init(MLAT, FF, (int)gridDim.x, (int)blockIdx.x);
+    EpiNone E{};
+    pg8::gemm_phase<EpiNone, pg8::StaticOrder, true, true>(lds, g, S, E);
+}
+constexpr int LDS_BYTES = 163840;
 
 namespace att {
 typedef short bf16x8 __attribute__((ext_vector_type(8)));
 typedef short s16x4 __attribute__((ext_vector_type(4)));
 typedef short v4i16_t __attribute__((ext_vector_type(4)));
 typedef float f32x16 __attribute__((ext_vector_type(16)));
-constexpr int RING_BUF = 32768;
+constexpr int NBUF = 4, RING_BUF = 32768;
 constexpr int OFF_STAGE = 0;
 constexpr int OFF_WSF = 135168;
 constexpr int OFF_RPB = 137216;
@@ -500,31 +553,60 @@
 __device__ __forceinline__ int crow(int r, int hi) { return (r & 3) + 8 * (r >> 2) + 4 * hi; }
 __device__ __forceinline__ s16x4 vtr(LAS const unsigned char* p) { return __builtin_bit_cast(s16x4, __builtin_amdgcn_ds_read_tr16_b64_v4i16((LAS v4i16_t*)p)); }
 struct TileSrc { const bf16_t* k; const bf16_t* v; int pitch; };
-template <int NP> struct Stage { u32x4 kreg[NP], vreg[NP]; };
-template <int NP> __device__ __forceinline__ void stage_load(Stage<NP>& s, const TileSrc& src, int tid) {
-#pragma unroll
-    for (int i = 0; i < NP; ++i) { const int p = tid + 512 * i, key = p & 63, c = p >> 6;
-        s.kreg[i] = *(const u32x4*)(src.k + (size_t)key * src.pitch + c * 8);
-        const int kv = (c & 3) * 16 + ((p & 63) >> 2);
-        s.vreg[i] = *(const u32x4*)(src.v + (size_t)kv * src.pitch + (c >> 2) * 32 + (p & 3) * 8); }
-}
-template <int NP> __device__ __forceinline__ void stage_write(const Stage<NP>& s, LAS unsigned char* buf, int tid) {
-#pragma unroll
-    for (int i = 0; i < NP; ++i) { const int p = tid + 512 * i;
-        *(LAS u32x4*)(buf + p * 16) = s.kreg[i];
-        *(LAS u32x4*)(buf + NP * 8192 + p * 16) = s.vreg[i]; }
-}
-template <int NC> struct WaveState { f32x16 o[NC]; float m, l; bf16x8 qr[4]; };
-__device__ __forceinline__ void qkt(f32x16& p0, f32x16& p1, LAS const unsigned char* kslot, const bf16x8 (&qr)[4], int r32, int hi) {
-    LAS const unsigned char* kb = kslot + hi * 1024 + r32 * 16;
+template <bool DIFF> __device__ __forceinline__ void tile_dma(const TileSrc& s, unsigned ldsbuf, int wid, int lane) {
+    if (DIFF) {
+#pragma unroll
+        for (int i = 0; i < 2; ++i) { const int pc = wid * 2 + i, key = pc * 4 + (lane >> 4), u = lane & 15;
+            glds16(s.k + (size_t)key * s.pitch + ((u ^ (key & 15)) << 3), (unsigned)__builtin_amdgcn_readfirstlane(ldsbuf + pc * 1024));
+            glds16(s.v + (size_t)key * s.pitch + (((u >> 2) ^ (key & 3)) << 5) + ((u & 3) << 3), (unsigned)__builtin_amdgcn_readfirstlane(ldsbuf + 16384 + pc * 1024)); }
+    } else {
+        const int key = wid * 8 + (lane >> 3), u = lane & 7;
+        glds16(s.k + (size_t)key * s.pitch + ((u ^ ((key >> 1) & 7)) << 3), (unsigned)__builtin_amdgcn_readfirstlane(ldsbuf + wid * 1024));
+        glds16(s.v + (size_t)key * s.pitch + (((u >> 2) ^ ((key >> 1) & 1)) << 5) + ((u & 3) << 3), (unsigned)__builtin_amdgcn_readfirstlane(ldsbuf + 8192 + wid * 1024));
+    }
+}
+template <bool DIFF> struct Lay { int koff[4]; int vb[DIFF ? 4 : 2]; };
+template <bool DIFF> __device__ __forceinline__ void lay_init(Lay<DIFF>& L, int lane, int map) {
+    const int r32 = lane & 31, hi = lane >> 5, q = (lane & 15) >> 2, g1 = (lane >> 4) & 1, pp = lane & 3;
+#pragma unroll
+    for (int d0 = 0; d0 < 4; ++d0) L.koff[d0] = DIFF ? r32 * 256 + (((8 * map + 2 * d0 + hi) ^ (r32 & 15)) << 4) : r32 * 128 + (((2 * d0 + hi) ^ ((r32 >> 1) & 7)) << 4);
+#pragma unroll
+    for (int c = 0; c < (DIFF ? 4 : 2); ++c) L.vb[c] = DIFF ? (4 * hi + q) * 256 + ((c ^ q) << 6) + g1 * 32 + pp * 8 : (4 * hi + q) * 128 + ((c ^ ((q >> 1) & 1)) << 6) + g1 * 32 + pp * 8;
+}
+#define ATT_BAR() asm volatile("s_waitcnt lgkmcnt(0)\n\ts_barrier" ::: "memory")
+#define ATT_WAIT_BAR(N) asm volatile("s_waitcnt vmcnt(" #N ") lgkmcnt(0)\n\ts_barrier" ::: "memory")
+template <int NC> struct WaveState { f32x16 o[NC]; f32x16 p0, p1; u32x4 pw[4]; float m, l; bf16x8 qr[4]; };
+template <bool DIFF> __device__ __forceinline__ void qkt(f32x16& p0, f32x16& p1, LAS const unsigned char* kimg, const Lay<DIFF>& L, const bf16x8 (&qr)[4]) {
+#pragma unroll
+    for (int r = 0; r < 16; ++r) { p0[r] = 0.f; p1[r] = 0.f; }
 #pragma unroll
     for (int d0 = 0; d0 < 4; ++d0) {
-        const bf16x8 b0 = *(LAS const bf16x8*)(kb + d0 * 2048), b1 = *(LAS const bf16x8*)(kb + d0 * 2048 + 512);
+        const bf16x8 b0 = *(LAS const bf16x8*)(kimg + L.koff[d0]), b1 = *(LAS const bf16x8*)(kimg + L.koff[d0] + (DIFF ? 8192 : 4096));
         p0 = __builtin_amdgcn_mfma_f32_32x32x16_bf16(b0, qr[d0], p0, 0, 0, 0);
         p1 = __builtin_amdgcn_mfma_f32_32x32x16_bf16(b1, qr[d0], p1, 0, 0, 0);
     }
 }
-template <int NC> __device__ __forceinline__ void softmax_pv(f32x16& p0, f32x16& p1, WaveState<NC>& st, LAS const unsigned char* vl, LAS float* wsf, int r32, int hi) {
+template <bool DIFF, int NC> __device__ __forceinline__ void pv(WaveState<NC>& st, LAS const unsigned char* vimg, const Lay<DIFF>& L) {
+    constexpr int SS = DIFF ? 4096 : 2048;
+#pragma unroll
+    for (int c = 0; c < NC; ++c)
+#pragma unroll
+        for (int s = 0; s < 4; ++s) {
+            const s16x4 lo = vtr(vimg + L.vb[c] + s * SS), hv = vtr(vimg + L.vb[c] + s * SS + SS / 2);
+            const bf16x8 vf = {lo[0], lo[1], lo[2], lo[3], hv[0], hv[1], hv[2], hv[3]};
+            st.o[c] = __builtin_amdgcn_mfma_f32_32x32x16_bf16(__builtin_bit_cast(bf16x8, st.pw[s]), vf, st.o[c], 0, 0, 0);
+        }
+}
+template <bool DIFF, int NC, bool DO_PV, bool DO_QK> __device__ __forceinline__ void mblock(WaveState<NC>& st, LAS const unsigned char* vimg, LAS const unsigned char* kimg, const Lay<DIFF>& L) {
+    if (DO_PV) pv<DIFF, NC>(st, vimg, L);
+    if (DO_QK) qkt<DIFF>(st.p0, st.p1, kimg, L, st.qr);
+    constexpr int NM = (DO_PV ? NC * 4 : 0) + (DO_QK ? 8 : 0);
+    __builtin_amdgcn_sched_group_barrier(0x100, 6, 0);
+#pragma unroll
+    for (int i = 0; i < NM; ++i) { __builtin_amdgcn_sched_group_barrier(0x008, 1, 0); __builtin_amdgcn_sched_group_barrier(0x100, 2, 0); }
+}
+template <int NC> __device__ __forceinline__ void softmax_block(WaveState<NC>& st, LAS float* wsf, int r32, int hi) {
+    f32x16& p0 = st.p0; f32x16& p1 = st.p1;
     float mx = fmaxf(p0[0], p1[0]);
 #pragma unroll
     for (int r = 1; r < 16; ++r) mx = fmaxf(mx, fmaxf(p0[r], p1[r]));
@@ -542,61 +624,108 @@
 #pragma unroll
     for (int r = 0; r < 16; ++r) { p0[r] = __builtin_amdgcn_exp2f(p0[r] - st.m); p1[r] = __builtin_amdgcn_exp2f(p1[r] - st.m); rs += p0[r] + p1[r]; }
     st.l += rs;
-    u32x4 pw[4];
+#pragma unroll
+    for (int i = 0; i < 4; ++i) { st.pw[0][i] = pk2(p0[2 * i], p0[2 * i + 1]); st.pw[1][i] = pk2(p0[8 + 2 * i], p0[9 + 2 * i]); st.pw[2][i] = pk2(p1[2 * i], p1[2 * i + 1]); st.pw[3][i] = pk2(p1[8 + 2 * i], p1[9 + 2 * i]); }
+}
+template <int NC> __device__ __forceinline__ void state_init(WaveState<NC>& st, const bf16_t* qrow) {
+#pragma unroll
+    for (int d0 = 0; d0 < 4; ++d0) st.qr[d0] = *(const bf16x8*)(qrow + 16 * d0);
+#pragma unroll
+    for (int c = 0; c < NC; ++c)
+#pragma unroll
+        for (int r = 0; r < 16; ++r) st.o[c][r] = 0.f;
+#pragma unroll
+    for (int s = 0; s < 4; ++s) st.pw[s] = (u32x4){0u, 0u, 0u, 0u};
+    st.m = NEGBIG; st.l = 0.f;
+}
+
+struct DiffCtx { const bf16_t* qkv; const bf16_t* kvc; int b, h; unsigned lds0; int wid, lane; };
+__device__ __forceinline__ TileSrc diff_tile(const DiffCtx& c, int t) {
+    if (t < 32) { const bf16_t* base = c.qkv + (size_t)(c.b * SEQ + t * 64) * NQKV; return TileSrc{base + 1024 + 128 * c.h, base + 2048 + 128 * c.h, NQKV}; }
+    const bf16_t* base = c.kvc + (size_t)(c.b * CTX + (t - 32) * 64) * NKVC; return TileSrc{base + 128 * c.h, base + 1024 + 128 * c.h, NKVC};
+}
+__device__ __forceinline__ float max3f(float a, float b, float c) { float r; asm("v_max3_f32 %0, %1, %2, %3" : "=v"(r) : "v"(a), "v"(b), "v"(c)); return r; }
+__device__ __forceinline__ float rowmax32(const f32x16& p0, const f32x16& p1) {
+    float a = max3f(p0[0], p0[1], p1[0]), b = max3f(p0[2], p0[3], p1[1]); a = max3f(a, p1[2], p1[3]);
+#pragma unroll
+    for (int r = 4; r < 16; r += 4) { a = max3f(a, p0[r], p0[r + 1]); b = max3f(b, p0[r + 2], p0[r + 3]); a = max3f(a, p1[r], p1[r + 1]); b = max3f(b, p1[r + 2], p1[r + 3]); }
+    float m = max3f(a, b, b);
+    auto rr = __builtin_amdgcn_permlane32_swap(__float_as_uint(m), __float_as_uint(m), false, false);
+    return max3f(__uint_as_float(rr[0]), __uint_as_float(rr[1]), __uint_as_float(rr[1]));
+}
+__device__ __forceinline__ void exp_pack(const f32x16& s0, const f32x16& s1, const float m, u32x4 (&pw)[4], float& rs_out) {
+    float p0[16], p1[16]; float rs = 0.f;
+#pragma unroll
+    for (int r = 0; r < 16; ++r) { p0[r] = __builtin_amdgcn_exp2f(s0[r] - m); p1[r] = __builtin_amdgcn_exp2f(s1[r] - m); rs += p0[r] + p1[r]; }
+    rs_out = rs;
 #pragma unroll
     for (int i = 0; i < 4; ++i) { pw[0][i] = pk2(p0[2 * i], p0[2 * i + 1]); pw[1][i] = pk2(p0[8 + 2 * i], p0[9 + 2 * i]); pw[2][i] = pk2(p1[2 * i], p1[2 * i + 1]); pw[3][i] = pk2(p1[8 + 2 * i], p1[9 + 2 * i]); }
-#pragma unroll
-    for (int c = 0; c < NC; ++c)
-#pragma unroll
-        for (int s = 0; s < 4; ++s) {
-            const s16x4 lo = vtr(vl + c * 4096 + s * 1024), hv = vtr(vl + c * 4096 + s * 1024 + 512);
-            const bf16x8 vf = {lo[0], lo[1], lo[2], lo[3], hv[0], hv[1], hv[2], hv[3]};
-            st.o[c] = __builtin_amdgcn_mfma_f32_32x32x16_bf16(__builtin_bit_cast(bf16x8, pw[s]), vf, st.o[c], 0, 0, 0);
+}
+template <bool DIFF> __device__ __forceinline__ void qkt_from(f32x16& p0, f32x16& p1, const f32x16& init, LAS const unsigned char* kimg, const Lay<DIFF>& L, const bf16x8 (&qr)[4]) {
+#pragma unroll
+    for (int d0 = 0; d0 < 4; ++d0) {
+        const bf16x8 b0 = *(LAS const bf16x8*)(kimg + L.koff[d0]), b1 = *(LAS const bf16x8*)(kimg + L.koff[d0] + (DIFF ? 8192 : 4096));
+        p0 = __builtin_amdgcn_mfma_f32_32x32x16_bf16(b0, qr[d0], d0 == 0 ? init : p0, 0, 0, 0);
+        p1 = __builtin_amdgcn_mfma_f32_32x32x16_bf16(b1, qr[d0], d0 == 0 ? init : p1, 0, 0, 0);
+    }
+}
+__device__ __forceinline__ void diff_loop3(WaveState<4>& st, const DiffCtx& c, LAS unsigned char* lds, LAS float* wsf, const Lay<true>& L, int r32, int hi) {
+    constexpr int NT = 36;
+    for (int t = 0; t < NT; ++t) {
+        if (t + 2 < NT) tile_dma<true>(diff_tile(c, t + 2), c.lds0 + ((t + 2) & 3) * RING_BUF, c.wid, c.lane);
+        const int tv = t ? t - 1 : 0, tk = (t + 1 < NT) ? t + 1 : t;
+        const float mx = rowmax32(st.p0, st.p1);
+        const bool need = __any(mx > st.m + THR);
+        const float m_use = need ? fmaxf(st.m, mx) : st.m, alpha = __builtin_amdgcn_exp2f(st.m - m_use);
+        u32x4 pwn[4]; float rs; f32x16 n0, n1;
+        exp_pack(st.p0, st.p1, m_use, pwn, rs);
+        pv<true, 4>(st, lds + (tv & 3) * RING_BUF + 16384, L);
+        qkt<true>(n0, n1, lds + (tk & 3) * RING_BUF, L, st.qr);
+        __builtin_amdgcn_sched_group_barrier(0x100, 6, 0);
+#pragma unroll
+        for (int i = 0; i < 24; ++i) { __builtin_amdgcn_sched_group_barrier(0x008, 1, 0); __builtin_amdgcn_sched_group_barrier(0x100, 2, 0); __builtin_amdgcn_sched_group_barrier(0x402, 5, 0); }
+        asm volatile("" : "+v"(pwn[0]), "+v"(pwn[1]), "+v"(pwn[2]), "+v"(pwn[3]), "+v"(rs));
+        if (need) {
+            if (hi == 0) wsf[r32] = alpha;
+#pragma unroll
+            for (int r = 0; r < 16; ++r) { const float a = wsf[crow(r, hi)];
+#pragma unroll
+                for (int cc = 0; cc < 4; ++cc) st.o[cc][r] *= a; }
+            st.l *= alpha; st.m = m_use;
         }
-}
-template <int NC> __device__ __forceinline__ void state_init(WaveState<NC>& st, const bf16_t* qrow) {
-#pragma unroll
-    for (int d0 = 0; d0 < 4; ++d0) st.qr[d0] = *(const bf16x8*)(qrow + 16 * d0);
-#pragma unroll
-    for (int c = 0; c < NC; ++c)
-#pragma unroll
-        for (int r = 0; r < 16; ++r) st.o[c][r] = 0.f;
-    st.m = NEGBIG; st.l = 0.f;
-}
-
-__device__ __forceinline__ void diff_unit(const Params& p, LAS unsigned char* lds, const int tid, int b, int h, int qb, float lam) {
+        st.l += rs;
+#pragma unroll
+        for (int s = 0; s < 4; ++s) st.pw[s] = pwn[s];
+        st.p0 = n0; st.p1 = n1;
+        ATT_WAIT_BAR(0);
+    }
+    pv<true, 4>(st, lds + ((NT - 1) & 3) * RING_BUF + 16384, L);
+    ATT_WAIT_BAR(0);
+}
+__device__ __forceinline__ void diff_unit(const Params& p, LAS unsigned char* lds, const int tid_in, int b, int h, int qb, float lam, const int var) {
+    int tid = tid_in; asm volatile("" : "+v"(tid));
     const int lane = tid & 63, r32 = lane & 31, hi = lane >> 5, wid = __builtin_amdgcn_readfirstlane(tid >> 6), rg = wid & 3, map = wid >> 2;
-    const bf16_t* qkv = (const bf16_t*)(p.ws + WS_QKV); const bf16_t* kvc = (const bf16_t*)(p.ws + WS_KVC); bf16_t* mix = (bf16_t*)(p.ws + WS_MIX);
+    const bf16_t* qkv = (const bf16_t*)(p.ws + WS_QKV); bf16_t* mix = (bf16_t*)(p.ws + ((var & 8) ? WS_A2 : WS_MIX));
     LAS float* wsf = (LAS float*)(lds + OFF_WSF) + wid * 64;
-    const int lanebase = (4 * hi + ((lane & 15) >> 2)) * 64 + ((lane >> 4) & 1) * 32 + (lane & 3) * 8;
+    Lay<true> L; lay_init<true>(L, lane, map);
+    const DiffCtx c{qkv, (const bf16_t*)(p.ws + WS_KVC), b, h, (unsigned)(uintptr_t)lds, wid, lane};
+    if (!(var & 4)) { tile_dma<true>(diff_tile(c, 0), c.lds0, wid, lane); tile_dma<true>(diff_tile(c, 1), c.lds0 + RING_BUF, wid, lane); }
     WaveState<4> st;
     state_init<4>(st, qkv + (size_t)(b * SEQ + qb * 128 + rg * 32 + r32) * NQKV + 128 * h + 64 * map + 8 * hi);
-    auto tile_src = [&](int t) -> TileSrc {
-        if (t < 32) { const bf16_t* base = qkv + (size_t)(b * SEQ + t * 64) * NQKV; return TileSrc{base + 1024 + 128 * h, base + 2048 + 128 * h, NQKV}; }
-        const bf16_t* base = kvc + (size_t)(b * CTX + (t - 32) * 64) * NKVC; return TileSrc{base + 128 * h, base + 1024 + 128 * h, NKVC}; };
-    Stage<2> sg;
-    stage_load<2>(sg, tile_src(0), tid); stage_write<2>(sg, lds, tid);
-    __syncthreads();
-    for (int t = 0; t < 36; ++t) {
-        LAS unsigned char* cur = lds + (t & 1) * RING_BUF;
-        if (t + 1 < 36) stage_load<2>(sg, tile_src(t + 1), tid);
-        f32x16 p0, p1;
-#pragma unroll
-        for (int r = 0; r < 16; ++r) { p0[r] = 0.f; p1[r] = 0.f; }
-        qkt(p0, p1, cur + map * 8192, st.qr, r32, hi);
-        softmax_pv<4>(p0, p1, st, cur + 16384 + lanebase, wsf, r32, hi);
-        if (t + 1 < 36) stage_write<2>(sg, lds + ((t + 1) & 1) * RING_BUF, tid);
+    ATT_WAIT_BAR(0);
+    qkt<true>(st.p0, st.p1, lds, L, st.qr);
+    diff_loop3(st, c, lds, wsf, L, r32, hi);
+    {   int tid2 = tid; asm volatile("" : "+v"(tid2));
+        const int lane2 = tid2 & 63, r32b = lane2 & 31, hib = lane2 >> 5;
+        float lt = st.l + __shfl_xor(st.l, 32);
+        if (hib == 0) wsf[r32b] = 1.0f / lt;
+        LAS float* stg = (LAS float*)(lds + OFF_STAGE);
+#pragma unroll
+        for (int r = 0; r < 16; ++r) { const float inv = wsf[crow(r, hib)]; const int R = map * 128 + rg * 32 + crow(r, hib);
+#pragma unroll
+            for (int cc = 0; cc < 4; ++cc) stg[R * 132 + 32 * cc + r32b] = st.o[cc][r] * inv; }
         __syncthreads();
-    }
-    {   float lt = st.l + __shfl_xor(st.l, 32);
-        if (hi == 0) wsf[r32] = 1.0f / lt;
-        LAS float* stg = (LAS float*)(lds + OFF_STAGE);
-#pragma unroll
-        for (int r = 0; r < 16; ++r) { const float inv = wsf[crow(r, hi)]; const int R = map * 128 + rg * 32 + crow(r, hi);
-#pragma unroll
-            for (int c = 0; c < 4; ++c) stg[R * 132 + 32 * c + r32] = st.o[c][r] * inv; }
-        __syncthreads();
-        const int row = tid >> 2, part = tid & 3;
+        const int row = tid2 >> 2, part = tid2 & 3;
         float o[32]; float ss = 0.f;
 #pragma unroll
         for (int i = 0; i < 8; ++i) { const f32x4 a = *(LAS const f32x4*)(stg + row * 132 + part * 32 + 4 * i), bb = *(LAS const f32x4*)(stg + (128 + row) * 132 + part * 32 + 4 * i);
@@ -610,76 +739,167 @@
             u32x4 w; w.x = pk2(o[8 * i] * rstd * g0.x, o[8 * i + 1] * rstd * g0.y); w.y = pk2(o[8 * i + 2] * rstd * g0.z, o[8 * i + 3] * rstd * g0.w);
             w.z = pk2(o[8 * i + 4] * rstd * g1.x, o[8 * i + 5] * rstd * g1.y); w.w = pk2(o[8 * i + 6] * rstd * g1.z, o[8 * i + 7] * rstd * g1.w);
             *(u32x4*)(dst + 8 * i) = w; }
+        asm volatile("s_waitcnt vmcnt(0)" ::: "memory");
         __syncthreads();
     }
 }
-__device__ __forceinline__ void na_unit(const Params& p, LAS unsigned char* lds, const int tid, int b, int hh, int rg4) {
-    const int lane = tid & 63, r32 = lane & 31, hi = lane >> 5, wid = __builtin_amdgcn_readfirstlane(tid >> 6);
-    const bf16_t* qkv = (const bf16_t*)(p.ws + WS_QKV); const bf16_t* kvc = (const bf16_t*)(p.ws + WS_KVC); bf16_t* mix = (bf16_t*)(p.ws + WS_MIX);
+constexpr int NA_SLOT = 16384;
+constexpr float MASKV = -3.0e38f;
+struct NaCtx { const bf16_t* qkv; const bf16_t* kvc; int b, hh, lo0, nrows; unsigned lds0; int wid, lane; };
+__device__ __forceinline__ TileSrc na_tile(const NaCtx& c, int i) {
+    if (i < c.nrows) { const bf16_t* base = c.qkv + (size_t)(c.b * SEQ + (c.lo0 + i) * 64) * NQKV; return TileSrc{base + 1536 + 64 * c.hh, base + 2560 + 64 * c.hh, NQKV}; }
+    const bf16_t* base = c.kvc + (size_t)(c.b * CTX + (i - c.nrows) * 64) * NKVC; return TileSrc{base + 512 + 64 * c.hh, base + 1536 + 64 * c.hh, NKVC};
+}
+struct NaState { f32x16 o[2]; f32x16 s0, s1; u32x4 pw[4]; float m, l; bf16x8 qr[4]; };
+template <int NK> __device__ __forceinline__ void na_pv(NaState& st, LAS const unsigned char* vimg, const int (&vb)[2]) {
+#pragma unroll
+    for (int cc = 0; cc < 2; ++cc)
+#pragma unroll
+        for (int s = 0; s < NK; ++s) {
+            const s16x4 lo = vtr(vimg + vb[cc] + s * 2048), hv = vtr(vimg + vb[cc] + s * 2048 + 1024);
+            const bf16x8 vf = {lo[0], lo[1], lo[2], lo[3], hv[0], hv[1], hv[2], hv[3]};
+            st.o[cc] = __builtin_amdgcn_mfma_f32_32x32x16_bf16(__builtin_bit_cast(bf16x8, st.pw[s]), vf, st.o[cc], 0, 0, 0);
+        }
+}
+template <bool TWO> __device__ __forceinline__ void na_qk(f32x16& n0, f32x16& n1, LAS const unsigned char* kimg, const int (&koff)[4], const bf16x8 (&qr)[4]) {
+#pragma unroll
+    for (int r = 0; r < 16; ++r) { n0[r] = 0.f; if (TWO) n1[r] = 0.f; }
+#pragma unroll
+    for (int d0 = 0; d0 < 4; ++d0) {
+        n0 = __builtin_amdgcn_mfma_f32_32x32x16_bf16(*(LAS const bf16x8*)(kimg + koff[d0]), qr[d0], n0, 0, 0, 0);
+        if (TWO) n1 = __builtin_amdgcn_mfma_f32_32x32x16_bf16(*(LAS const bf16x8*)(kimg + koff[d0] + 4096), qr[d0], n1, 0, 0, 0);
+    }
+}
+__device__ __forceinline__ void na_rescale(NaState& st, LAS float* wsf, float alpha, float m_use, int r32, int hi) {
+    if (hi == 0) wsf[r32] = alpha;
+#pragma unroll
+    for (int r = 0; r < 16; ++r) { const float a = wsf[crow(r, hi)]; st.o[0][r] *= a; st.o[1][r] *= a; }
+    st.l *= alpha; st.m = m_use;
+}
+__device__ __forceinline__ void na_unit(const Params& p, LAS unsigned char* lds, const int tid_in, int b, int hh, int rg4) {
+    int tid = tid_in; asm volatile("" : "+v"(tid));
+    const int lane = tid & 63, r32 = lane & 31, hi = lane >> 5, wid = __builtin_amdgcn_readfirstlane(tid >> 6), pr = wid >> 2, cb = wid & 3;
+    const bf16_t* qkv = (const bf16_t*)(p.ws + WS_QKV); bf16_t* mix = (bf16_t*)(p.ws + WS_MIX);
     LAS float* wsf = (LAS float*)(lds + OFF_WSF) + wid * 64;
     LAS float* rpbL = (LAS float*)(lds + OFF_RPB);
-    const int lanebase = (4 * hi + ((lane & 15) >> 2)) * 64 + ((lane >> 4) & 1) * 32 + (lane & 3) * 8;
-    const int gr = 4 * rg4 + (wid >> 1), chh = wid & 1, jq = 32 * chh + r32;
-    const int start = min(max(gr - 4, 0), 24), cs = min(max(jq - 8, 0), 48);
-    const int kr_lo = min(max(4 * rg4 - 4, 0), 24), kr_hi = min(max(4 * rg4 - 1, 0), 24) + 7, nlat = kr_hi - kr_lo + 1, nt = nlat + 4;
+    const int r0 = 4 * rg4;
+    const int lo0 = min(max(r0 - 4, 0), 24), hi0 = min(max(r0 - 3, 0), 24) + 7, lo1 = min(max(r0 - 2, 0), 24), hi1 = min(max(r0 - 1, 0), 24) + 7;
+    const int d = lo1 - lo0, nrows = hi1 - lo0 + 1, n0c = hi0 - lo0 + 1, n1c = hi1 - lo1 + 1, S_lat = max(n0c, n1c), ntiles = nrows + 4;
+    const int off = pr ? d : 0, np = pr ? n1c : n0c;
+    const NaCtx c{qkv, (const bf16_t*)(p.ws + WS_KVC), b, hh, lo0, nrows, (unsigned)(uintptr_t)lds, wid, lane};
+    for (int i = 0; i < d + 3; ++i) tile_dma<false>(na_tile(c, i), c.lds0 + (i & 7) * NA_SLOT, wid, lane);
     if (tid < 465) rpbL[tid] = p.rpb[hh * 465 + tid] * LOG2E;
-    WaveState<2> st;
-    state_init<2>(st, qkv + (size_t)(b * SEQ + gr * 64 + jq) * NQKV + 512 + 64 * hh + 8 * hi);
-    auto tile_src = [&](int t) -> TileSrc {
-        if (t < nlat) { const bf16_t* base = qkv + (size_t)(b * SEQ + (kr_lo + t) * 64) * NQKV; return TileSrc{base + 1536 + 64 * hh, base + 2560 + 64 * hh, NQKV}; }
-        const bf16_t* base = kvc + (size_t)(b * CTX + (t - nlat) * 64) * NKVC; return TileSrc{base + 512 + 64 * hh, base + 1536 + 64 * hh, NKVC}; };
-    Stage<1> sg;
-    stage_load<1>(sg, tile_src(0), tid); stage_write<1>(sg, lds, tid);
-    __syncthreads();
-    for (int t = 0; t < nt; ++t) {
-        LAS unsigned char* cur = lds + (t & 1) * RING_BUF;
-        if (t + 1 < nt) stage_load<1>(sg, tile_src(t + 1), tid);
-        const int kr = kr_lo + t;
-        const bool lat = t < nlat;
-        const bool active = !lat || (kr >= start && kr < start + 8);
-        if (active) {
-            f32x16 p0, p1;
-#pragma unroll
-            for (int r = 0; r < 16; ++r) { p0[r] = 0.f; p1[r] = 0.f; }
-            qkt(p0, p1, cur, st.qr, r32, hi);
-            if (lat) {
-                const int dbase = (kr - gr + 7) * 31 + 15 - jq;
-#pragma unroll
-                for (int r = 0; r < 16; ++r) {
-                    const int jk0 = crow(r, hi), jk1 = jk0 + 32;
-                    const bool v0 = (jk0 >= cs) && (jk0 < cs + 16), v1 = (jk1 >= cs) && (jk1 < cs + 16);
-                    const float b0 = rpbL[v0 ? dbase + jk0 : 0], b1 = rpbL[v1 ? dbase + jk1 : 0];
-                    p0[r] = v0 ? p0[r] + b0 : NEGBIG; p1[r] = v1 ? p1[r] + b1 : NEGBIG;
-                }
-            }
-            softmax_pv<2>(p0, p1, st, cur + 8192 + lanebase, wsf, r32, hi);
-        }
-        if (t + 1 < nt) stage_write<1>(sg, lds + ((t + 1) & 1) * RING_BUF, tid);
-        __syncthreads();
-    }
-    {   float lt = st.l + __shfl_xor(st.l, 32);
-        if (hi == 0) wsf[r32] = 1.0f / lt;
+    const int qrow = r0 + 2 * pr + (r32 >> 4), jq = 16 * cb + (r32 & 15), kc0 = (cb == 0) ? 0 : (cb == 1) ? 8 : (cb == 2) ? 24 : 32;
+    const int qstart = min(max(qrow - 4, 0), 24), cs = min(max(jq - 8, 0), 48);
+    NaState st;
+#pragma unroll
+    for (int d0 = 0; d0 < 4; ++d0) st.qr[d0] = *(const bf16x8*)(qkv + (size_t)(b * SEQ + qrow * 64 + jq) * NQKV + 512 + 64 * hh + 8 * hi + 16 * d0);
+#pragma unroll
+    for (int r = 0; r < 16; ++r) { st.o[0][r] = 0.f; st.o[1][r] = 0.f; }
+#pragma unroll
+    for (int s = 0; s < 4; ++s) st.pw[s] = (u32x4){0u, 0u, 0u, 0u};
+    st.m = NEGBIG; st.l = 0.f;
+    unsigned cmask = 0u;
+#pragma unroll
+    for (int r = 0; r < 16; ++r) { const int jk = kc0 + crow(r, hi); if (jk >= cs && jk < cs + 16) cmask |= 1u << r; }
+    int koffL[4], koffC[4], vbL[2], vbC[2];
+    {   const int q = (lane & 15) >> 2, g1 = (lane >> 4) & 1, pp = lane & 3, keyL = kc0 + r32;
+#pragma unroll
+        for (int d0 = 0; d0 < 4; ++d0) { koffL[d0] = keyL * 128 + (((2 * d0 + hi) ^ ((keyL >> 1) & 7)) << 4); koffC[d0] = r32 * 128 + (((2 * d0 + hi) ^ ((r32 >> 1) & 7)) << 4); }
+#pragma unroll
+        for (int cc = 0; cc < 2; ++cc) { vbC[cc] = (4 * hi + q) * 128 + ((cc ^ ((q >> 1) & 1)) << 6) + g1 * 32 + pp * 8; vbL[cc] = vbC[cc] + kc0 * 128; } }
+    const int bias_base = 15 - jq + kc0 + 4 * hi;
+    asm volatile("s_waitcnt vmcnt(2) lgkmcnt(0)\n\ts_barrier" ::: "memory");
+    na_qk<false>(st.s0, st.s1, lds + (off & 7) * NA_SLOT, koffL, st.qr);
+    for (int s = 0; s < S_lat; ++s) {
+        if (s + d + 3 < ntiles) tile_dma<false>(na_tile(c, s + d + 3), c.lds0 + ((s + d + 3) & 7) * NA_SLOT, wid, lane);
+        const bool live = s < np;
+        const int ic = off + (live ? s : np - 1), ipv = off + (s ? min(s, np) - 1 : 0), inx = off + min(s + 1, np - 1);
+        const int kr = lo0 + ic;
+        {   const bool rowok = live && kr >= qstart && kr < qstart + 8;
+            LAS const float* bp = rpbL + (kr - qrow + 7) * 31 + bias_base;
+#pragma unroll
+            for (int r = 0; r < 16; ++r) { const float bv = bp[(r & 3) + 8 * (r >> 2)]; st.s0[r] = (rowok && ((cmask >> r) & 1u)) ? st.s0[r] + bv : MASKV; } }
+        float mx = max3f(st.s0[0], st.s0[1], st.s0[2]);
+#pragma unroll
+        for (int r = 3; r < 15; r += 2) mx = max3f(mx, st.s0[r], st.s0[r + 1]);
+        mx = max3f(mx, st.s0[15], st.s0[15]);
+        { auto rr = __builtin_amdgcn_permlane32_swap(__float_as_uint(mx), __float_as_uint(mx), false, false); mx = max3f(__uint_as_float(rr[0]), __uint_as_float(rr[1]), __uint_as_float(rr[1])); }
+        const bool need = __any(mx > st.m + THR);
+        const float m_use = need ? fmaxf(st.m, mx) : st.m, alpha = __builtin_amdgcn_exp2f(st.m - m_use);
+        u32x4 pwn[2]; float rs = 0.f;
+        {   float e[16];
+#pragma unroll
+            for (int r = 0; r < 16; ++r) { e[r] = __builtin_amdgcn_exp2f(st.s0[r] - m_use); rs += e[r]; }
+#pragma unroll
+            for (int i = 0; i < 4; ++i) { pwn[0][i] = pk2(e[2 * i], e[2 * i + 1]); pwn[1][i] = pk2(e[8 + 2 * i], e[9 + 2 * i]); } }
+        f32x16 n0, n1;
+        na_pv<2>(st, lds + (ipv & 7) * NA_SLOT + 8192, vbL);
+        na_qk<false>(n0, n1, lds + (inx & 7) * NA_SLOT, koffL, st.qr);
+        __builtin_amdgcn_sched_group_barrier(0x100, 4, 0);
+#pragma unroll
+        for (int i = 0; i < 8; ++i) { __builtin_amdgcn_sched_group_barrier(0x008, 1, 0); __builtin_amdgcn_sched_group_barrier(0x100, 2, 0); __builtin_amdgcn_sched_group_barrier(0x402, 12, 0); }
+        asm volatile("" : "+v"(pwn[0]), "+v"(pwn[1]), "+v"(rs));
+        if (need) na_rescale(st, wsf, alpha, m_use, r32, hi);
+        st.l += rs; st.pw[0] = pwn[0]; st.pw[1] = pwn[1]; st.s0 = n0;
+        if (s + d + 3 < ntiles) asm volatile("s_waitcnt vmcnt(2) lgkmcnt(0)\n\ts_barrier" ::: "memory");
+        else asm volatile("s_waitcnt vmcnt(0) lgkmcnt(0)\n\ts_barrier" ::: "memory");
+    }
+    na_pv<2>(st, lds + ((off + np - 1) & 7) * NA_SLOT + 8192, vbL);
+    na_qk<true>(st.s0, st.s1, lds + (nrows & 7) * NA_SLOT, koffC, st.qr);
+#pragma unroll
+    for (int s = 0; s < 4; ++s) st.pw[s] = (u32x4){0u, 0u, 0u, 0u};
+    for (int cs4 = 0; cs4 < 4; ++cs4) {
+        const int gs = S_lat + cs4;
+        if (gs + d + 3 < ntiles) tile_dma<false>(na_tile(c, gs + d + 3), c.lds0 + ((gs + d + 3) & 7) * NA_SLOT, wid, lane);
+        const int ipv = nrows + (cs4 ? cs4 - 1 : 0), inx = nrows + min(cs4 + 1, 3);
+        const float mx = rowmax32(st.s0, st.s1);
+        const bool need = __any(mx > st.m + THR);
+        const float m_use = need ? fmaxf(st.m, mx) : st.m, alpha = __builtin_amdgcn_exp2f(st.m - m_use);
+        u32x4 pwn[4]; float rs; f32x16 n0, n1;
+        exp_pack(st.s0, st.s1, m_use, pwn, rs);
+        na_pv<4>(st, lds + (ipv & 7) * NA_SLOT + 8192, vbC);
+        na_qk<true>(n0, n1, lds + (inx & 7) * NA_SLOT, koffC, st.qr);
+        __builtin_amdgcn_sched_group_barrier(0x100, 6, 0);
+#pragma unroll
+        for (int i = 0; i < 16; ++i) { __builtin_amdgcn_sched_group_barrier(0x008, 1, 0); __builtin_amdgcn_sched_group_barrier(0x100, 2, 0); __builtin_amdgcn_sched_group_barrier(0x402, 8, 0); }
+        asm volatile("" : "+v"(pwn[0]), "+v"(pwn[1]), "+v"(pwn[2]), "+v"(pwn[3]), "+v"(rs));
+        if (need) na_rescale(st, wsf, alpha, m_use, r32, hi);
+        st.l += rs;
+#pragma unroll
+        for (int s = 0; s < 4; ++s) st.pw[s] = pwn[s];
+        st.s0 = n0; st.s1 = n1;
+        if (gs + d + 3 < ntiles) asm volatile("s_waitcnt vmcnt(2) lgkmcnt(0)\n\ts_barrier" ::: "memory");
+        else asm volatile("s_waitcnt vmcnt(0) lgkmcnt(0)\n\ts_barrier" ::: "memory");
+    }
+    na_pv<4>(st, lds + ((nrows + 3) & 7) * NA_SLOT + 8192, vbC);
+    asm volatile("s_waitcnt vmcnt(0) lgkmcnt(0)\n\ts_barrier" ::: "memory");
+    {   int tid2 = tid; asm volatile("" : "+v"(tid2));
+        const int lane2 = tid2 & 63, r32b = lane2 & 31, hib = lane2 >> 5;
+        float lt = st.l + __shfl_xor(st.l, 32);
+        if (hib == 0) wsf[r32b] = 1.0f / lt;
         LAS float* stg = (LAS float*)(lds + OFF_STAGE) + wid * (32 * 68);
 #pragma unroll
-        for (int r = 0; r < 16; ++r) { const float inv = wsf[crow(r, hi)];
-#pragma unroll
-            for (int c = 0; c < 2; ++c) stg[crow(r, hi) * 68 + 32 * c + r32] = st.o[c][r] * inv; }
-        const int row = lane >> 1, half = lane & 1;
-        bf16_t* dst = mix + (size_t)(b * SEQ + gr * 64 + 32 * chh + row) * DM + 512 + 64 * hh + half * 32;
+        for (int r = 0; r < 16; ++r) { const float inv = wsf[crow(r, hib)];
+#pragma unroll
+            for (int cc = 0; cc < 2; ++cc) stg[crow(r, hib) * 68 + 32 * cc + r32b] = st.o[cc][r] * inv; }
+        const int row = lane2 >> 1, half = lane2 & 1;
+        bf16_t* dst = mix + (size_t)(b * SEQ + (r0 + 2 * pr + (row >> 4)) * 64 + 16 * cb + (row & 15)) * DM + 512 + 64 * hh + half * 32;
 #pragma unroll
         for (int i = 0; i < 4; ++i) { const f32x4 a = *(LAS const f32x4*)(stg + row * 68 + half * 32 + 8 * i), c4 = *(LAS const f32x4*)(stg + row * 68 + half * 32 + 8 * i + 4);
             u32x4 w; w.x = pk2(a.x, a.y); w.y = pk2(a.z, a.w); w.z = pk2(c4.x, c4.y); w.w = pk2(c4.z, c4.w);
             *(u32x4*)(dst + 8 * i) = w; }
+        asm volatile("s_waitcnt vmcnt(0)" ::: "memory");
         __syncthreads();
     }
 }
 }
-__device__ __forceinline__ void phase_attn(const Params& p, LAS unsigned char* lds) {
+__device__ __forceinline__ void phase_attn(const Params& p, LAS unsigned char* lds, const int which = 3, const int var = 0) {
     const int G = (int)gridDim.x, bx = (int)blockIdx.x, vcu = (G % 8 == 0) ? (bx % 8) * (G / 8) + bx / 8 : bx;
     const float lam = *(const float*)(p.ws + WS_LAM);
     const int tid = opaque_tid();
-    for (int u = vcu; u < 2048; u += G) att::diff_unit(p, lds, tid, u >> 6, (u >> 4) & 3, u & 15, lam);
-    for (int u = vcu; u < 2048; u += G) att::na_unit(p, lds, tid, u >> 6, (u >> 3) & 7, u & 7);
+    if (which & 1) for (int u = vcu; u < 2048; u += G) att::diff_unit(p, lds, tid, u >> 6, (u >> 4) & 3, u & 15, lam, var);
+    if (which & 2) for (int u = vcu; u < 2048; u += G) att::na_unit(p, lds, tid, u >> 6, (u >> 3) & 7, u & 7);
 }
 
 __device__ __forceinline__ void phase_final(const Params& p, int gw, int NGW, int lane) {
@@ -696,6 +916,83 @@
 #ifndef PHASE_MASK
 #define PHASE_MASK 255
 #endif
+#ifndef ATT_VAR
+#define ATT_VAR 0
+#endif
+#ifndef REPEAT_MASK
+#define REPEAT_MASK 0
+#endif
+constexpr int LDS_MISC = 163840 - 64;
+constexpr int CW_BAR = 4096;
+#define RLX_AGENT __ATOMIC_RELAXED, __HIP_MEMORY_SCOPE_AGENT
+#define XB_TMO      128
+#define XB_XCNT(j)  (256  + 64 * (j))
+#define XB_XSUB(j)  (1280 + 64 * (j))
+#define XB_XGEN(j)  (2304 + 64 * (j))
+#define XB_TOP      3328
+#define XB_TOPGEN   3392
+#define XCD_BAR_WORDS 3456
+#define XB_SPIN_CAP (1u << 18)
+
+__device__ __forceinline__ unsigned xb_ld(unsigned* p)              { return __hip_atomic_load(p, __ATOMIC_RELAXED, __HIP_MEMORY_SCOPE_AGENT); }
+__device__ __forceinline__ unsigned xb_add(unsigned* p, unsigned v) { return __hip_atomic_fetch_add(p, v, __ATOMIC_RELAXED, __HIP_MEMORY_SCOPE_AGENT); }
+__device__ __forceinline__ unsigned xb_xcc_id() { return (unsigned)__builtin_amdgcn_s_getreg((3 << 11) | 20) & 0xFu; }
+#define XB_SPIN(cond, bar) do { unsigned _sp = 0; while (cond) { __builtin_amdgcn_s_sleep(1); \
+    if ((++_sp & 255u) == 0u) { if (xb_ld(&(bar)[XB_TMO])) break; if (_sp > XB_SPIN_CAP) { atomicAdd(&(bar)[XB_TMO], 1u); break; } } } } while (0)
+
+struct XcdBarrier {
+    unsigned* bar; unsigned x;
+    volatile LAS unsigned* st;
+};
+
+__device__ __forceinline__ XcdBarrier xcd_barrier_post(unsigned* bar, volatile LAS unsigned* st) {
+    XcdBarrier b; b.bar = bar; b.x = xb_xcc_id(); b.st = st;
+    if (threadIdx.x == 0) (void)xb_add(&bar[XB_XCNT(b.x)], 1u);
+    return b;
+}
+__device__ __forceinline__ void xcd_barrier_complete(unsigned* bar, unsigned x, unsigned& nloc, unsigned& nx) {
+    const unsigned G = gridDim.x * gridDim.y * gridDim.z;
+    unsigned sum, cnt, mine, sp = 0u;
+    for (;;) {
+        sum = 0u; cnt = 0u; mine = 0u;
+#pragma unroll
+        for (unsigned j = 0; j < 16; ++j) { const unsigned c = xb_ld(&bar[XB_XCNT(j)]); sum += c; cnt += (c > 0u) ? 1u : 0u; mine = (j == x) ? c : mine; }
+        if (sum == G) break;
+        __builtin_amdgcn_s_sleep(1);
+        if ((++sp & 255u) == 0u) { if (xb_ld(&bar[XB_TMO])) break; if (sp > XB_SPIN_CAP) { atomicAdd(&bar[XB_TMO], 1u); break; } }
+    }
+    nloc = mine > 0u ? mine : 1u; nx = cnt > 0u ? cnt : 1u;
+}
+
+__device__ __forceinline__ void xcd_barrier(const XcdBarrier& b) {
+    asm volatile("s_waitcnt vmcnt(0)" ::: "memory");
+    __syncthreads();
+    if (threadIdx.x == 0) {
+        unsigned* bar = b.bar;
+        __builtin_amdgcn_s_waitcnt(0);
+        unsigned nloc = b.st[0], nx = b.st[1];
+        if (nloc == 0u) { xcd_barrier_complete(bar, b.x, nloc, nx); b.st[0] = nloc; b.st[1] = nx; }
+        const unsigned old = xb_add(&bar[XB_XSUB(b.x)], 1u);
+        const unsigned gen = old / nloc;
+        if (old + 1u == (gen + 1u) * nloc) {
+            __builtin_amdgcn_fence(__ATOMIC_RELEASE, "agent");
+            asm volatile("s_waitcnt vmcnt(0)" ::: "memory");
+            const unsigned og = xb_add(&bar[XB_TOP], 1u);
+            const unsigned tg = og / nx;
+            if (og + 1u == (tg + 1u) * nx) xb_add(&bar[XB_TOPGEN], 1u);
+            else XB_SPIN(xb_ld(&bar[XB_TOPGEN]) == tg, bar);
+            __builtin_amdgcn_fence(__ATOMIC_ACQUIRE, "agent");
+            xb_add(&bar[XB_XGEN(b.x)], 1u);
+            asm volatile("s_waitcnt vmcnt(0)" ::: "memory");
+        } else {
+            XB_SPIN(xb_ld(&bar[XB_XGEN(b.x)]) == gen, bar);
+            __builtin_amdgcn_fence(__ATOMIC_ACQUIRE, "agent");
+            asm volatile("s_waitcnt vmcnt(0)" ::: "memory");
+        }
+    }
+    __syncthreads();
+}
+
 typedef const Params __attribute__((address_space(4))) CParams;
 __device__ __forceinline__ Params kparams() {
 #if defined(__HIP_DEVICE_COMPILE__)
@@ -708,21 +1005,33 @@
 __global__ __launch_bounds__(512, 2) void k_mega(Params p_unused) {
     extern __shared__ __attribute__((aligned(16))) unsigned char lds[];
     cg::grid_group grid = cg::this_grid();
-    if (PHASE_MASK & 1) { const Params p = kparams(); PH_IDS; phase_prep_a(p, (float*)lds + wid * 2112, gw, NGW, lane); }
+    volatile LAS unsigned* MISC = (volatile LAS unsigned*)((LAS unsigned char*)lds + LDS_MISC);
+    if (threadIdx.x < 16) MISC[threadIdx.x] = 0u;
+    __syncthreads();
+    XcdBarrier bar;
+    { const Params p = kparams(); bar = xcd_barrier_post((unsigned*)(p.ws + WS_CTL) + CW_BAR, MISC); }
+#define SEAM() xcd_barrier(bar)
+#define RUN(k, call) do { if (PHASE_MASK & (1 << (k))) { call; } if (REPEAT_MASK & (1 << (k))) { SEAM(); call; } } while (0)
+    RUN(0, { const Params p = kparams(); PH_IDS; phase_prep_a(p, (float*)lds + wid * 2112, gw, NGW, lane); });
     grid.sync();
-    if (PHASE_MASK & 2) { const Params p = kparams(); PH_IDS; phase_prep_b(p, (float*)lds + wid * 2112, gw, NGW, lane); }
-    grid.sync();
-    if (PHASE_MASK & 4) { const Params p = kparams(); phase_qkv(p, (LAS unsigned char*)lds); }
-    grid.sync();
-    if (PHASE_MASK & 8) { const Params p = kparams(); phase_attn(p, (LAS unsigned char*)lds); }
-    grid.sync();
-    if (PHASE_MASK & 16) { const Params p = kparams(); phase_outproj(p, (LAS unsigned char*)lds); }
-    grid.sync();
-    if (PHASE_MASK & 32) { const Params p = kparams(); phase_fc1(p, (LAS unsigned char*)lds); }
-    grid.sync();
-    if (PHASE_MASK & 64) { const Params p = kparams(); phase_fc2(p, (LAS unsigned char*)lds); }
-    grid.sync();
-    if (PHASE_MASK & 128) { const Params p = kparams(); PH_IDS; phase_final(p, gw, NGW, lane); }
+    RUN(1, { const Params p = kparams(); PH_IDS; phase_prep_b(p, (float*)lds + wid * 2112, gw, NGW, lane); });
+    SEAM();
+    RUN(2, { const Params p = kparams(); phase_qkv(p, (LAS unsigned char*)lds); });
+    SEAM();
+    RUN(3, { const Params p = kparams(); phase_attn(p, (LAS unsigned char*)lds); });
+    if (REPEAT_MASK & 256) { SEAM(); const Params p = kparams(); phase_attn(p, (LAS unsigned char*)lds, 1, ATT_VAR); }
+    if (REPEAT_MASK & 512) { SEAM(); const Params p = kparams(); phase_attn(p, (LAS unsigned char*)lds, 2); }
+    SEAM();
+    RUN(4, { const Params p = kparams(); phase_outproj(p, (LAS unsigned char*)lds); });
+    SEAM();
+    if (PHASE_MASK & 32) { const Params p = kparams(); phase_rstd1(p); }
+    SEAM();
+    RUN(5, { const Params p = kparams(); phase_fc1(p, (LAS unsigned char*)lds); });
+    if (REPEAT_MASK & 1024) { SEAM(); const Params p = kparams(); phase_fc1_noepi(p, (LAS unsigned char*)lds); }
+    SEAM();
+    RUN(6, { const Params p = kparams(); phase_fc2(p, (LAS unsigned char*)lds); });
+    SEAM();
+    RUN(7, { const Params p = kparams(); PH_IDS; phase_final(p, gw, NGW, lane); });
 }
 
 extern "C" void kernel_launch(void* const* d_in, const int* in_sizes, int n_in, void* d_out, int out_size, void* d_ws, size_t ws_size, hipStream_t stream) {
```

New measurement: 2.668 ms. -13.5%, faster.
